# Kernel tuning notes

Measured on AMD Instinct MI355X. Metric: run time of the kernel, lower is better.

## Reference

```python
"""Bidirectional hybrid encoder trunk: DEPTH post-norm (DeepNorm) residual layers.

Each layer:
  z = x @ w_in  (one combined input projection, columns partitioned into head groups)
  head group A (8 heads): multi-head latent attention (DeepSeek-V3 style) with low-rank
      compressed q and kv, RMSNorm on the latents, decoupled rotary key shared over heads,
      dense bidirectional softmax attention swept over 128-query blocks.
  head group B (8 channel blocks): Griffin recurrent branch: centred width-4 depthwise
      conv -> bidirectional RG-LRU (separate gates / decay per direction, summed),
      multiplied by a GeLU gate branch.
  y = concat(A, B) @ w_out;  x = LN(alpha * x + y)
  x = LN(alpha * x + relu(x @ w_up)^2 @ w_down)

Inputs: x (BATCH, SEQ, D_MODEL) float32, positions (BATCH, SEQ) int32, per-layer
parameters stacked on a leading DEPTH axis. Output: (BATCH, SEQ, D_MODEL).
"""
import jax
import jax.numpy as jnp
from jax import lax

D_MODEL = 2048
BATCH = 8
SEQ = 4096
DEPTH = 4

ATTN_HEADS = 8
QK_NOPE_DIM = 128
QK_ROPE_DIM = 64
QK_HEAD_DIM = QK_NOPE_DIM + QK_ROPE_DIM
V_HEAD_DIM = 128
Q_LORA_RANK = 512
KV_LORA_RANK = 512
ATTN_WIDTH = ATTN_HEADS * V_HEAD_DIM
ROPE_THETA = 10000.0
Q_BLOCK = 128

LRU_WIDTH = D_MODEL - ATTN_WIDTH
LRU_BLOCKS = 8
LRU_BLOCK_DIM = LRU_WIDTH // LRU_BLOCKS
LRU_C = 8.0
CONV_WIDTH = 4
CONV_LEFT = 2
N_DIRS = 2

D_FF = 4 * D_MODEL

LN_EPS = 1e-5
RMS_EPS = 1e-6
DEEPNORM_ALPHA = (2.0 * DEPTH) ** 0.25
DEEPNORM_BETA = (8.0 * DEPTH) ** -0.25

IN_WIDTH = Q_LORA_RANK + KV_LORA_RANK + QK_ROPE_DIM + 2 * LRU_WIDTH
SPLIT_POINTS = (
    Q_LORA_RANK,
    Q_LORA_RANK + KV_LORA_RANK,
    Q_LORA_RANK + KV_LORA_RANK + QK_ROPE_DIM,
    Q_LORA_RANK + KV_LORA_RANK + QK_ROPE_DIM + LRU_WIDTH,
)


def layer_norm(x, g, b):
    xf = x.astype(jnp.float32)
    mu = jnp.mean(xf, axis=-1, keepdims=True)
    xc = xf - mu
    var = jnp.mean(xc * xc, axis=-1, keepdims=True)
    return (xc * lax.rsqrt(var + LN_EPS) * g.astype(jnp.float32) + b.astype(jnp.float32)).astype(x.dtype)


def rms_norm(x, g):
    xf = x.astype(jnp.float32)
    ms = jnp.mean(xf * xf, axis=-1, keepdims=True)
    return (xf * lax.rsqrt(ms + RMS_EPS) * g.astype(jnp.float32)).astype(x.dtype)


def rope_tables(positions):
    inv_freq = ROPE_THETA ** (-jnp.arange(0, QK_ROPE_DIM, 2, dtype=jnp.float32) / QK_ROPE_DIM)
    ang = positions.astype(jnp.float32)[..., None] * inv_freq
    return jnp.cos(ang), jnp.sin(ang)


def apply_rotary(x, cos, sin):
    xf = x.astype(jnp.float32)
    x1, x2 = jnp.split(xf, 2, axis=-1)
    return jnp.concatenate([x1 * cos - x2 * sin, x2 * cos + x1 * sin], axis=-1).astype(x.dtype)


def mla_heads(c_q, c_kv, k_pe, cos, sin, q_norm_g, kv_norm_g, w_uq, w_ukv):
    B, S, _ = c_q.shape
    q = (rms_norm(c_q, q_norm_g) @ w_uq).reshape(B, S, ATTN_HEADS, QK_HEAD_DIM)
    q_nope, q_pe = jnp.split(q, [QK_NOPE_DIM], axis=-1)
    q_pe = apply_rotary(q_pe, cos[:, :, None, :], sin[:, :, None, :])
    q = jnp.concatenate([q_nope, q_pe], axis=-1)
    kv = (rms_norm(c_kv, kv_norm_g) @ w_ukv).reshape(B, S, ATTN_HEADS, QK_NOPE_DIM + V_HEAD_DIM)
    k_nope, v = jnp.split(kv, [QK_NOPE_DIM], axis=-1)
    k_pe = apply_rotary(k_pe, cos, sin)
    k = jnp.concatenate(
        [k_nope, jnp.broadcast_to(k_pe[:, :, None, :], (B, S, ATTN_HEADS, QK_ROPE_DIM))], axis=-1)
    scale = QK_HEAD_DIM ** -0.5
    n_blk = S // Q_BLOCK
    q_blocks = q.reshape(B, n_blk, Q_BLOCK, ATTN_HEADS, QK_HEAD_DIM).transpose(1, 0, 2, 3, 4)

    def attend_block(qb):
        s = jnp.einsum('bqhd,bkhd->bhqk', qb, k).astype(jnp.float32) * scale
        p = jax.nn.softmax(s, axis=-1).astype(v.dtype)
        return jnp.einsum('bhqk,bkhd->bqhd', p, v)

    o = lax.map(attend_block, q_blocks)
    return o.transpose(1, 0, 2, 3, 4).reshape(B, S, ATTN_WIDTH)


def centred_depthwise_conv(x, w, b):
    S = x.shape[1]
    xp = jnp.pad(x, ((0, 0), (CONV_LEFT, CONV_WIDTH - 1 - CONV_LEFT), (0, 0)))
    y = xp[:, 0:S] * w[0]
    for tap in range(1, CONV_WIDTH):
        y = y + xp[:, tap:tap + S] * w[tap]
    return y + b


def lru_combine(left, right):
    a1, b1 = left
    a2, b2 = right
    return a1 * a2, a2 * b1 + b2


def rg_lru_bidirectional(x, w_a, b_a, w_i, b_i, lam):
    B, S, W = x.shape
    xf = x.astype(jnp.float32)
    xb = xf.reshape(B, S, LRU_BLOCKS, LRU_BLOCK_DIM)
    outs = []
    for d in range(N_DIRS):
        r = jax.nn.sigmoid(jnp.einsum('bshi,hij->bshj', xb, w_a[d].astype(jnp.float32))
                           + b_a[d].astype(jnp.float32)).reshape(B, S, W)
        i = jax.nn.sigmoid(jnp.einsum('bshi,hij->bshj', xb, w_i[d].astype(jnp.float32))
                           + b_i[d].astype(jnp.float32)).reshape(B, S, W)
        log_a = -LRU_C * r * jax.nn.softplus(-lam[d].astype(jnp.float32))
        a = jnp.exp(log_a)
        u = jnp.sqrt(-jnp.expm1(2.0 * log_a)) * (i * xf)
        _, h = lax.associative_scan(lru_combine, (a, u), axis=1, reverse=(d == 1))
        outs.append(h)
    return (outs[0] + outs[1]).astype(x.dtype)


def setup_inputs(seed: int = 0) -> dict:
    key = jax.random.key(seed)
    ks = jax.random.split(key, 28)

    def normal(k, shape, std):
        return jax.random.normal(k, shape, jnp.float32) * std

    x = normal(ks[0], (BATCH, SEQ, D_MODEL), 1.0)
    offs = jax.random.randint(ks[1], (BATCH, 1), 0, SEQ, dtype=jnp.int32)
    positions = (jnp.arange(SEQ, dtype=jnp.int32)[None, :] + offs).astype(jnp.int32)
    ln_in_g = 1.0 + normal(ks[2], (D_MODEL,), 0.01)
    ln_in_b = normal(ks[3], (D_MODEL,), 0.01)

    w_in = normal(ks[4], (DEPTH, D_MODEL, IN_WIDTH), D_MODEL ** -0.5)
    q_norm_g = 1.0 + normal(ks[5], (DEPTH, Q_LORA_RANK), 0.01)
    kv_norm_g = 1.0 + normal(ks[6], (DEPTH, KV_LORA_RANK), 0.01)
    w_uq = normal(ks[7], (DEPTH, Q_LORA_RANK, ATTN_HEADS * QK_HEAD_DIM), Q_LORA_RANK ** -0.5)
    kv_col_scale = jnp.tile(jnp.concatenate([jnp.ones((QK_NOPE_DIM,), jnp.float32),
                                             jnp.full((V_HEAD_DIM,), DEEPNORM_BETA, jnp.float32)]),
                            ATTN_HEADS)
    w_ukv = normal(ks[8], (DEPTH, KV_LORA_RANK, ATTN_HEADS * (QK_NOPE_DIM + V_HEAD_DIM)),
                   KV_LORA_RANK ** -0.5) * kv_col_scale

    conv_w = normal(ks[9], (DEPTH, CONV_WIDTH, LRU_WIDTH), CONV_WIDTH ** -0.5)
    conv_b = normal(ks[10], (DEPTH, LRU_WIDTH), 0.01)
    rg_w_a = normal(ks[11], (DEPTH, N_DIRS, LRU_BLOCKS, LRU_BLOCK_DIM, LRU_BLOCK_DIM), LRU_BLOCK_DIM ** -0.5)
    rg_b_a = normal(ks[12], (DEPTH, N_DIRS, LRU_BLOCKS, LRU_BLOCK_DIM), 0.01)
    rg_w_i = normal(ks[13], (DEPTH, N_DIRS, LRU_BLOCKS, LRU_BLOCK_DIM, LRU_BLOCK_DIM), LRU_BLOCK_DIM ** -0.5)
    rg_b_i = normal(ks[14], (DEPTH, N_DIRS, LRU_BLOCKS, LRU_BLOCK_DIM), 0.01)
    a_c = jax.random.uniform(ks[15], (DEPTH, N_DIRS, LRU_WIDTH), jnp.float32, 0.9, 0.999)
    s = a_c ** (1.0 / LRU_C)
    rg_lambda = jnp.log(s) - jnp.log1p(-s)

    w_out = normal(ks[16], (DEPTH, D_MODEL, D_MODEL), D_MODEL ** -0.5 * DEEPNORM_BETA)
    ln1_g = 1.0 + normal(ks[17], (DEPTH, D_MODEL), 0.01)
    ln1_b = normal(ks[18], (DEPTH, D_MODEL), 0.01)
    w_up = normal(ks[19], (DEPTH, D_MODEL, D_FF), D_MODEL ** -0.5)
    w_down = normal(ks[20], (DEPTH, D_FF, D_MODEL), D_FF ** -0.5 * DEEPNORM_BETA)
    ln2_g = 1.0 + normal(ks[21], (DEPTH, D_MODEL), 0.01)
    ln2_b = normal(ks[22], (DEPTH, D_MODEL), 0.01)
    return {
        'x': x, 'positions': positions, 'ln_in_g': ln_in_g, 'ln_in_b': ln_in_b,
        'w_in': w_in, 'q_norm_g': q_norm_g, 'kv_norm_g': kv_norm_g, 'w_uq': w_uq, 'w_ukv': w_ukv,
        'conv_w': conv_w, 'conv_b': conv_b, 'rg_w_a': rg_w_a, 'rg_b_a': rg_b_a,
        'rg_w_i': rg_w_i, 'rg_b_i': rg_b_i, 'rg_lambda': rg_lambda,
        'w_out': w_out, 'ln1_g': ln1_g, 'ln1_b': ln1_b,
        'w_up': w_up, 'w_down': w_down, 'ln2_g': ln2_g, 'ln2_b': ln2_b,
    }


def reference(x, positions, ln_in_g, ln_in_b, w_in, q_norm_g, kv_norm_g, w_uq, w_ukv,
              conv_w, conv_b, rg_w_a, rg_b_a, rg_w_i, rg_b_i, rg_lambda,
              w_out, ln1_g, ln1_b, w_up, w_down, ln2_g, ln2_b):
    cos, sin = rope_tables(positions)
    h = layer_norm(x, ln_in_g, ln_in_b)
    for l in range(DEPTH):
        z = h @ w_in[l]
        c_q, c_kv, k_pe, x_lru, g_lru = jnp.split(z, SPLIT_POINTS, axis=-1)
        y_attn = mla_heads(c_q, c_kv, k_pe, cos, sin, q_norm_g[l], kv_norm_g[l], w_uq[l], w_ukv[l])
        x_conv = centred_depthwise_conv(x_lru, conv_w[l], conv_b[l])
        y_lru = jax.nn.gelu(g_lru) * rg_lru_bidirectional(
            x_conv, rg_w_a[l], rg_b_a[l], rg_w_i[l], rg_b_i[l], rg_lambda[l])
        y = jnp.concatenate([y_attn, y_lru], axis=-1) @ w_out[l]
        h = layer_norm(DEEPNORM_ALPHA * h + y, ln1_g[l], ln1_b[l])
        f = jnp.square(jax.nn.relu(h @ w_up[l])) @ w_down[l]
        h = layer_norm(DEEPNORM_ALPHA * h + f, ln2_g[l], ln2_b[l])
    return h
```

## Files before the change

### kernel.hip

```cpp
#include <hip/hip_runtime.h>
#include <hip/hip_cooperative_groups.h>
#include <cstdio>
#include <cstdint>
namespace cg = cooperative_groups;
#ifndef REP_THIN
#define REP_THIN 0
#endif
#ifndef REP_ATT
#define REP_ATT 0
#endif

#define LAS __attribute__((address_space(3)))
typedef unsigned short bf16_t;
typedef short bf16x8 __attribute__((ext_vector_type(8)));
typedef short s16x4 __attribute__((ext_vector_type(4)));
typedef float f32x4 __attribute__((ext_vector_type(4)));
typedef float f32x2 __attribute__((ext_vector_type(2)));
typedef float f32x16 __attribute__((ext_vector_type(16)));
typedef unsigned u32x4 __attribute__((ext_vector_type(4)));
typedef unsigned u32x2 __attribute__((ext_vector_type(2)));

constexpr int M_ = 32768, DM = 2048, SEQ = 4096, NBATCH = 8, DEPTH = 4;
constexpr int NIN = 3136, NINP = 3328, DFF = 8192;
constexpr float ALPHA = 1.6817928305074290f;
constexpr float LN_EPS = 1e-5f, RMS_EPS = 1e-6f;
constexpr size_t MiB = 1ull << 20;
constexpr size_t WS_HB = 0;
constexpr size_t WS_W = 128 * MiB;
constexpr size_t W_IN = WS_W, W_UQ = W_IN + (size_t)NINP * 2048 * 2, W_UKV = W_UQ + 1536ull * 512 * 2, W_G = W_UKV + 2048ull * 512 * 2,
                 W_OUT = W_G + 8ull * 512 * 128 * 2, W_UP = W_OUT + 2048ull * 2048 * 2, W_DN = W_UP + 8192ull * 2048 * 2, W_END = W_DN + 8192ull * 2048 * 2;
static_assert(W_END <= 218 * MiB, "weights region");
constexpr size_t WS_COS = 218 * MiB, WS_SIN = 222 * MiB, WS_SP = 226 * MiB;
constexpr size_t WS_BIG = 228 * MiB;
constexpr size_t WS_F = WS_BIG;
constexpr size_t WS_GG = WS_BIG, WS_XC = WS_BIG + 64 * MiB, WS_YCAT = WS_BIG + 128 * MiB, WS_SSQ = WS_BIG + 256 * MiB, WS_KPE = WS_BIG + 258 * MiB,
                 WS_CQ = WS_BIG + 262 * MiB, WS_CKV = WS_BIG + 294 * MiB, WS_XL = WS_BIG + 326 * MiB, WS_AU = WS_BIG + 262 * MiB  ,
                 WS_Q = WS_BIG + 518 * MiB, WS_KV = WS_BIG + 614 * MiB, WS_PH = WS_BIG + 742 * MiB, WS_END = WS_BIG + 750 * MiB;
static_assert(WS_END <= 1024 * MiB, "workspace");

struct Params { const float* in[23]; float* out; unsigned char* ws; };

__device__ __forceinline__ int otid() { int t = threadIdx.x; asm volatile("" : "+v"(t)); return t; }
__device__ __forceinline__ unsigned cvt_pk_bf16(float lo, float hi) { unsigned r; asm volatile("v_cvt_pk_bf16_f32 %0, %1, %2" : "=v"(r) : "v"(lo), "v"(hi)); return r; }
__device__ __forceinline__ float bf_lo(unsigned w) { return __uint_as_float(w << 16); }
__device__ __forceinline__ float bf_hi(unsigned w) { return __uint_as_float(w & 0xffff0000u); }
__device__ __forceinline__ float sigmoidf_(float x) { return __builtin_amdgcn_rcpf(1.0f + __builtin_amdgcn_exp2f(-1.4426950408889634f * x)); }
__device__ __forceinline__ float gelu_tanh(float x) { const float z = 0.7978845608028654f * (x + 0.044715f * x * x * x); return x * sigmoidf_(2.0f * z); }
__device__ __forceinline__ u32x4 pack8(const f32x4 a, const f32x4 b) { u32x4 w; w.x = cvt_pk_bf16(a[0], a[1]); w.y = cvt_pk_bf16(a[2], a[3]); w.z = cvt_pk_bf16(b[0], b[1]); w.w = cvt_pk_bf16(b[2], b[3]); return w; }

namespace pg8 {
constexpr int BM = 256, BK = 64, HALF = 128, HTB = HALF * BK * 2, STAGE_BYTES = 8 * HTB, NXCD = 8, WGM = 8;
__host__ __device__ __forceinline__ int lds_byte(int r, int c) { const int st = (r >> 4) * 2 + (c >> 5), rr = r & 15, cc = c & 31, ob = rr * 64 + cc * 2; return st * 1024 + (ob ^ (((ob >> 9) & 1) << 5)); }
__host__ __device__ __forceinline__ void stage_rc(int b, int& R, int& C) { const int st = b / 1024, sb = b % 1024, swz = sb ^ (((sb >> 9) & 1) << 5); R = (st >> 1) * 16 + swz / 64; C = (st & 1) * 32 + (swz % 64) / 2; }
__host__ __device__ __forceinline__ int perm32(int rho) { const int n = rho >> 4, i = rho & 15; return 8 * (i >> 2) + 4 * n + (i & 3); }

struct Unit { int pm, pn, z; };
struct Order {
    int nM, nN, nZ, per, G, c;
    const char* A; const char* B; size_t a_pm, a_z, b_pn, b_z; int lda, ldb, K;
    __device__ __forceinline__ bool next(int i, Unit& u) const {
        const long L = (long)i * G + c; if (L >= (long)per * nZ) return false;
        u.z = (int)(L / per); int wgid = (int)(L % per);
        { const int q = per / NXCD, r = per % NXCD, xcd = wgid % NXCD, off = wgid / NXCD; wgid = (xcd < r ? xcd * (q + 1) : r * (q + 1) + (xcd - r) * q) + off; }
        const int nig = WGM * nN, gid = wgid / nig, fm = gid * WGM, gsz = (nM - fm) < WGM ? (nM - fm) : WGM;
        u.pm = fm + ((wgid % nig) % gsz); u.pn = (wgid % nig) / gsz; return true;
    }
    __device__ __forceinline__ const char* aptr(const Unit& u) const { return A + (size_t)u.pm * a_pm + (size_t)u.z * a_z; }
    __device__ __forceinline__ const char* bptr(const Unit& u) const { return B + (size_t)u.pn * b_pn + (size_t)u.z * b_z; }
};
__device__ __forceinline__ Order make_order(const void* A, int lda, const void* Bt, int ldb, int Mrows, int N, int K) {
    Order o; o.nM = Mrows / BM; o.nN = N / BM; o.nZ = 1; o.per = o.nM * o.nN; o.G = gridDim.x; o.c = blockIdx.x;
    o.A = (const char*)A; o.B = (const char*)Bt; o.a_pm = (size_t)BM * lda * 2; o.a_z = 0; o.b_pn = (size_t)BM * ldb * 2; o.b_z = 0; o.lda = lda; o.ldb = ldb; o.K = K; return o;
}

template <class Epi>
__device__ __forceinline__ void gemm_phase(LAS unsigned char* lds, const Order& S, const Epi& E) {
    const int tid = otid(), wid = __builtin_amdgcn_readfirstlane(tid >> 6), lane = tid & 63, wr = wid >> 2, wc = wid & 3, fr = lane & 15, fq = lane >> 4;
    const int nt = S.K / BK;
    unsigned voffA[2], voffB[2];
#pragma unroll
    for (int i = 0; i < 2; ++i) { int R, C; stage_rc(tid * 16 + i * 8192, R, C); const int Rb = Epi::PERM ? ((R & ~31) + perm32(R & 31)) : R;
        voffA[i] = (unsigned)(R * S.lda + C) * 2u; voffB[i] = (unsigned)(Rb * S.ldb + C) * 2u; }
    const size_t kstep = (size_t)(BK * 2);
    const size_t hstepA = (size_t)HALF * S.lda * 2, hstepB = (size_t)HALF * S.ldb * 2;
    const unsigned ldsw = (unsigned)wid * 1024u;
    const int aoff = lds_byte(wr * 64 + fr, fq * 8), boff = lds_byte(wc * 32 + fr, fq * 8);
#define PG8_SA(b, h) (((b) * 2 + (h)) * HTB)
#define PG8_SB(b, h) ((4 + (b) * 2 + (h)) * HTB)
#define PG8_STAGE(bufoff, gbase, voff) do { _Pragma("unroll") for (int _i = 0; _i < 2; ++_i) \
        __builtin_amdgcn_global_load_lds((const unsigned*)((const char*)(gbase) + (voff)[_i]), (LAS unsigned*)(lds + (bufoff) + ldsw + _i * 8192), 16, 0, 0); } while (0)
#define PG8_LDA(dst, b, h) do { _Pragma("unroll") for (int m = 0; m < 4; ++m) _Pragma("unroll") for (int k = 0; k < 2; ++k) dst[m][k] = *(const LAS bf16x8*)(lds + PG8_SA(b, h) + aoff + m * 2048 + k * 1024); } while (0)
#define PG8_LDB(dst, b, h) do { _Pragma("unroll") for (int n = 0; n < 2; ++n) _Pragma("unroll") for (int k = 0; k < 2; ++k) dst[n][k] = *(const LAS bf16x8*)(lds + PG8_SB(b, h) + boff + n * 2048 + k * 1024); } while (0)
#define PG8_MMA(ai, bj, At, Bt) do { __builtin_amdgcn_s_setprio(1); _Pragma("unroll") for (int m = 0; m < 4; ++m) _Pragma("unroll") for (int n = 0; n < 2; ++n) _Pragma("unroll") for (int k = 0; k < 2; ++k) \
        acc[ai][bj][m][n] = __builtin_amdgcn_mfma_f32_16x16x32_bf16(Bt[n][k], At[m][k], acc[ai][bj][m][n], 0, 0, 0); __builtin_amdgcn_s_setprio(0); } while (0)
#define PG8_WAIT_V(n) asm volatile("s_waitcnt vmcnt(" #n ")" ::: "memory")
#define PG8_WAIT_L(n) asm volatile("s_waitcnt lgkmcnt(" #n ")" ::: "memory")
#define PG8_BAR __builtin_amdgcn_s_barrier()
#define PG8_SCHED __builtin_amdgcn_sched_barrier(0)
    Unit cur, nxt; int ui = 0;
    if (!S.next(0, cur)) return;
    f32x4 acc[2][2][4][2];
#pragma unroll
    for (int a = 0; a < 2; ++a)
#pragma unroll
        for (int b = 0; b < 2; ++b)
#pragma unroll
            for (int m = 0; m < 4; ++m)
#pragma unroll
                for (int n = 0; n < 2; ++n) acc[a][b][m][n] = (f32x4){0.f, 0.f, 0.f, 0.f};
    bf16x8 At[4][2], B0[2][2], B1[2][2];
    const char* cA = S.aptr(cur); const char* cB = S.bptr(cur);
    PG8_STAGE(PG8_SB(0, 0), cB, voffB); PG8_STAGE(PG8_SA(0, 0), cA, voffA); PG8_STAGE(PG8_SB(0, 1), cB + hstepB, voffB); PG8_STAGE(PG8_SA(0, 1), cA + hstepA, voffA);
    if (wr == 1) PG8_BAR;
    PG8_WAIT_V(4); PG8_BAR;
    PG8_STAGE(PG8_SB(1, 0), cB + kstep, voffB); PG8_STAGE(PG8_SA(1, 0), cA + kstep, voffA); PG8_STAGE(PG8_SB(1, 1), cB + hstepB + kstep, voffB);
    PG8_WAIT_V(6); PG8_BAR;
    for (;;) {
        const bool has_next = S.next(ui + 1, nxt);
        const char* nA = has_next ? S.aptr(nxt) : cA; const char* nB = has_next ? S.bptr(nxt) : cB;
        for (int t = 0; t < nt; t += 2) {
            const bool last = (t == nt - 2);
            const char* a1 = cA + (size_t)(t + 1) * kstep;
            const char* a2 = last ? nA : cA + (size_t)(t + 2) * kstep; const char* b2 = last ? nB : cB + (size_t)(t + 2) * kstep;
            const char* a3 = a2 + kstep; const char* b3 = b2 + kstep;
            PG8_LDB(B0, 0, 0); PG8_SCHED; PG8_LDA(At, 0, 0); PG8_STAGE(PG8_SA(1, 1), a1 + hstepA, voffA);
            PG8_WAIT_L(8); PG8_BAR; PG8_WAIT_L(0); PG8_MMA(0, 0, At, B0); PG8_BAR; PG8_SCHED;
            PG8_LDB(B1, 0, 1); PG8_STAGE(PG8_SB(0, 0), b2, voffB);
            PG8_BAR; PG8_WAIT_L(0); PG8_MMA(0, 1, At, B1); PG8_BAR;
            PG8_LDA(At, 0, 1); PG8_STAGE(PG8_SA(0, 0), a2, voffA);
            PG8_BAR; PG8_WAIT_L(0); PG8_MMA(1, 0, At, B0); PG8_BAR; PG8_SCHED;
            PG8_STAGE(PG8_SB(0, 1), b2 + hstepB, voffB);
            PG8_WAIT_V(6); PG8_BAR; PG8_MMA(1, 1, At, B1); PG8_BAR;
            PG8_LDB(B0, 1, 0); PG8_SCHED; PG8_LDA(At, 1, 0); PG8_STAGE(PG8_SA(0, 1), a2 + hstepA, voffA);
            PG8_WAIT_L(8); PG8_BAR; PG8_WAIT_L(0); PG8_MMA(0, 0, At, B0); PG8_BAR; PG8_SCHED;
            PG8_LDB(B1, 1, 1); PG8_STAGE(PG8_SB(1, 0), b3, voffB);
            PG8_BAR; PG8_WAIT_L(0); PG8_MMA(0, 1, At, B1); PG8_BAR;
            PG8_LDA(At, 1, 1); PG8_STAGE(PG8_SA(1, 0), a3, voffA);
            PG8_BAR; PG8_WAIT_L(0); PG8_MMA(1, 0, At, B0); PG8_BAR; PG8_SCHED;
            PG8_STAGE(PG8_SB(1, 1), b3 + hstepB, voffB);
            PG8_WAIT_V(6); PG8_BAR; PG8_MMA(1, 1, At, B1); PG8_BAR;
        }
        E(acc, cur, wr, wc, fr, fq);
        if (!has_next) break;
#pragma unroll
        for (int a = 0; a < 2; ++a)
#pragma unroll
            for (int b = 0; b < 2; ++b)
#pragma unroll
                for (int m = 0; m < 4; ++m)
#pragma unroll
                    for (int n = 0; n < 2; ++n) acc[a][b][m][n] = (f32x4){0.f, 0.f, 0.f, 0.f};
        cur = nxt; cA = nA; cB = nB; ++ui;
    }
    PG8_WAIT_V(0);
    if (wr == 0) PG8_BAR;
    PG8_BAR;
#undef PG8_SA
#undef PG8_SB
#undef PG8_STAGE
#undef PG8_LDA
#undef PG8_LDB
#undef PG8_MMA
#undef PG8_WAIT_V
#undef PG8_WAIT_L
#undef PG8_BAR
#undef PG8_SCHED
}
}
using pg8::Unit;
typedef f32x4 Acc[2][2][4][2];

struct EpiIn {
    static constexpr bool PERM = true;
    bf16_t *cq, *ckv, *xl, *gg, *kpe; float* ssq; const float *cosT, *sinT;
    __device__ __forceinline__ void operator()(const Acc& acc, const Unit& u, int wr, int wc, int fr, int fq) const {
        const int row0 = u.pm * 256 + wr * 64 + fr, pn = u.pn;
        if (pn < 4) {
            bf16_t* base = (pn < 2 ? cq : ckv); const int col0 = (pn & 1) * 256 + wc * 32 + 8 * fq;
#pragma unroll
            for (int ai = 0; ai < 2; ++ai)
#pragma unroll
                for (int m = 0; m < 4; ++m) { const int row = row0 + ai * 128 + m * 16; float s = 0.f;
#pragma unroll
                    for (int bj = 0; bj < 2; ++bj) { const f32x4 v0 = acc[ai][bj][m][0], v1 = acc[ai][bj][m][1];
                        s += (v0[0] * v0[0] + v0[1] * v0[1]) + (v0[2] * v0[2] + v0[3] * v0[3]) + (v1[0] * v1[0] + v1[1] * v1[1]) + (v1[2] * v1[2] + v1[3] * v1[3]);
                        *(u32x4*)(base + (size_t)row * 512 + col0 + bj * 128) = pack8(v0, v1); }
                    s += __shfl_xor(s, 16); s += __shfl_xor(s, 32);
                    if (fq == 0) ssq[(size_t)row * 16 + pn * 4 + wc] = s; }
        } else if (pn < 8) {
            const int col0 = (pn - 4) * 256 + wc * 32 + 8 * fq;
#pragma unroll
            for (int ai = 0; ai < 2; ++ai)
#pragma unroll
                for (int m = 0; m < 4; ++m) { const int row = row0 + ai * 128 + m * 16;
#pragma unroll
                    for (int bj = 0; bj < 2; ++bj) *(u32x4*)(xl + (size_t)row * 1024 + col0 + bj * 128) = pack8(acc[ai][bj][m][0], acc[ai][bj][m][1]); }
        } else if (pn < 12) {
            const int col0 = (pn - 8) * 256 + wc * 32 + 8 * fq;
#pragma unroll
            for (int ai = 0; ai < 2; ++ai)
#pragma unroll
                for (int m = 0; m < 4; ++m) { const int row = row0 + ai * 128 + m * 16;
#pragma unroll
                    for (int bj = 0; bj < 2; ++bj) { f32x4 v0 = acc[ai][bj][m][0], v1 = acc[ai][bj][m][1];
#pragma unroll
                        for (int j = 0; j < 4; ++j) { v0[j] = gelu_tanh(v0[j]); v1[j] = gelu_tanh(v1[j]); }
                        *(u32x4*)(gg + (size_t)row * 1024 + col0 + bj * 128) = pack8(v0, v1); } }
        } else if (wc == 0) {
#pragma unroll
            for (int ai = 0; ai < 2; ++ai)
#pragma unroll
                for (int m = 0; m < 4; ++m) { const int row = row0 + ai * 128 + m * 16;
                    const f32x4 c0 = *(const f32x4*)(cosT + (size_t)row * 32 + 8 * fq), c1 = *(const f32x4*)(cosT + (size_t)row * 32 + 8 * fq + 4);
                    const f32x4 s0 = *(const f32x4*)(sinT + (size_t)row * 32 + 8 * fq), s1 = *(const f32x4*)(sinT + (size_t)row * 32 + 8 * fq + 4);
                    const f32x4 a0 = acc[ai][0][m][0], a1 = acc[ai][0][m][1], b0 = acc[ai][1][m][0], b1 = acc[ai][1][m][1];
                    *(u32x4*)(kpe + (size_t)row * 64 + 8 * fq) = pack8(a0 * c0 - b0 * s0, a1 * c1 - b1 * s1);
                    *(u32x4*)(kpe + (size_t)row * 64 + 32 + 8 * fq) = pack8(b0 * c0 + a0 * s0, b1 * c1 + a1 * s1); }
        }
    }
};
__device__ __forceinline__ float row_rstd(const float* ssq8) { const f32x4 a = *(const f32x4*)ssq8, b = *(const f32x4*)(ssq8 + 4);
    const float s = ((a[0] + a[1]) + (a[2] + a[3])) + ((b[0] + b[1]) + (b[2] + b[3])); return __builtin_amdgcn_rsqf(s * (1.0f / 512.0f) + RMS_EPS); }
struct EpiQ {
    static constexpr bool PERM = true;
    bf16_t* q; const float* ssq; const float *cosT, *sinT;
    __device__ __forceinline__ void operator()(const Acc& acc, const Unit& u, int wr, int wc, int fr, int fq) const {
        const int row0 = u.pm * 256 + wr * 64 + fr, pn = u.pn;
        if (pn < 4) {
            const int col0 = pn * 256 + wc * 32 + 8 * fq;
#pragma unroll
            for (int ai = 0; ai < 2; ++ai)
#pragma unroll
                for (int m = 0; m < 4; ++m) { const int row = row0 + ai * 128 + m * 16; const float rs = row_rstd(ssq + (size_t)row * 16);
#pragma unroll
                    for (int bj = 0; bj < 2; ++bj) *(u32x4*)(q + (size_t)row * 1536 + col0 + bj * 128) = pack8(acc[ai][bj][m][0] * rs, acc[ai][bj][m][1] * rs); }
        } else {
            const int head = 4 * (pn - 4) + wc;
#pragma unroll
            for (int ai = 0; ai < 2; ++ai)
#pragma unroll
                for (int m = 0; m < 4; ++m) { const int row = row0 + ai * 128 + m * 16; const float rs = row_rstd(ssq + (size_t)row * 16);
                    const f32x4 c0 = *(const f32x4*)(cosT + (size_t)row * 32 + 8 * fq), c1 = *(const f32x4*)(cosT + (size_t)row * 32 + 8 * fq + 4);
                    const f32x4 s0 = *(const f32x4*)(sinT + (size_t)row * 32 + 8 * fq), s1 = *(const f32x4*)(sinT + (size_t)row * 32 + 8 * fq + 4);
                    const f32x4 a0 = acc[ai][0][m][0] * rs, a1 = acc[ai][0][m][1] * rs, b0 = acc[ai][1][m][0] * rs, b1 = acc[ai][1][m][1] * rs;
                    *(u32x4*)(q + (size_t)row * 1536 + 1024 + head * 64 + 8 * fq) = pack8(a0 * c0 - b0 * s0, a1 * c1 - b1 * s1);
                    *(u32x4*)(q + (size_t)row * 1536 + 1024 + head * 64 + 32 + 8 * fq) = pack8(b0 * c0 + a0 * s0, b1 * c1 + a1 * s1); }
        }
    }
};
struct EpiKV {
    static constexpr bool PERM = true;
    bf16_t* kv; const float* ssq;
    __device__ __forceinline__ void operator()(const Acc& acc, const Unit& u, int wr, int wc, int fr, int fq) const {
        const int row0 = u.pm * 256 + wr * 64 + fr, col0 = u.pn * 256 + wc * 32 + 8 * fq;
#pragma unroll
        for (int ai = 0; ai < 2; ++ai)
#pragma unroll
            for (int m = 0; m < 4; ++m) { const int row = row0 + ai * 128 + m * 16; const float rs = row_rstd(ssq + (size_t)row * 16 + 8);
#pragma unroll
                for (int bj = 0; bj < 2; ++bj) *(u32x4*)(kv + (size_t)row * 2048 + col0 + bj * 128) = pack8(acc[ai][bj][m][0] * rs, acc[ai][bj][m][1] * rs); }
    }
};
struct EpiGate {
    static constexpr bool PERM = true;
    unsigned* au; const bf16_t* xc; const float *ba, *bi, *sp;
    __device__ __forceinline__ void operator()(const Acc& acc, const Unit& u, int wr, int wc, int fr, int fq) const {
        const int row0 = u.pm * 256 + wr * 64 + fr, d = u.pn, ch0 = u.z * 128 + wc * 32 + 8 * fq;
        unsigned* aud = au + (size_t)d * M_ * 1024;
#pragma unroll
        for (int n = 0; n < 2; ++n) {
            const int ch = ch0 + 4 * n;
            const f32x4 bav = *(const f32x4*)(ba + d * 1024 + ch), biv = *(const f32x4*)(bi + d * 1024 + ch), spv = *(const f32x4*)(sp + d * 1024 + ch) * (-8.0f * 1.4426950408889634f);
#pragma unroll
            for (int ai = 0; ai < 2; ++ai)
#pragma unroll
                for (int m = 0; m < 4; ++m) { const int row = row0 + ai * 128 + m * 16;
                    const u32x2 xw = *(const u32x2*)(xc + (size_t)row * 1024 + ch);
                    const float xv[4] = {bf_lo(xw.x), bf_hi(xw.x), bf_lo(xw.y), bf_hi(xw.y)};
                    u32x4 o;
#pragma unroll
                    for (int j = 0; j < 4; ++j) {
                        const float r = sigmoidf_(acc[ai][0][m][n][j] + bav[j]);
                        const float ig = sigmoidf_(acc[ai][1][m][n][j] + biv[j]);
                        const float a = __builtin_amdgcn_exp2f(r * spv[j]);
                        const float oma = 1.0f - a;
                        const float uu = __builtin_amdgcn_sqrtf(oma * (1.0f + a)) * ig * xv[j];
                        o[j] = cvt_pk_bf16(oma, uu); }
                    *(u32x4*)(aud + (size_t)row * 1024 + ch) = o; }
        }
    }
};
struct EpiRes {
    static constexpr bool PERM = false;
    float* out;
    __device__ __forceinline__ void operator()(const Acc& acc, const Unit& u, int wr, int wc, int fr, int fq) const {
        const int row0 = u.pm * 256 + wr * 64 + fr, col0 = u.pn * 256 + wc * 32 + 4 * fq;
#pragma unroll
        for (int ai = 0; ai < 2; ++ai)
#pragma unroll
            for (int m = 0; m < 4; ++m) { float* rowp = out + (size_t)(row0 + ai * 128 + m * 16) * 2048 + col0;
#pragma unroll
                for (int bj = 0; bj < 2; ++bj)
#pragma unroll
                    for (int n = 0; n < 2; ++n) { const f32x4 h = *(const f32x4*)(rowp + bj * 128 + n * 16); *(f32x4*)(rowp + bj * 128 + n * 16) = h * ALPHA + acc[ai][bj][m][n]; }
                asm volatile("" ::: "memory"); }
    }
};
struct EpiUp {
    static constexpr bool PERM = true;
    bf16_t* f;
    __device__ __forceinline__ void operator()(const Acc& acc, const Unit& u, int wr, int wc, int fr, int fq) const {
        const int row0 = u.pm * 256 + wr * 64 + fr, col0 = u.pn * 256 + wc * 32 + 8 * fq;
#pragma unroll
        for (int ai = 0; ai < 2; ++ai)
#pragma unroll
            for (int m = 0; m < 4; ++m) { const int row = row0 + ai * 128 + m * 16;
#pragma unroll
                for (int bj = 0; bj < 2; ++bj) { f32x4 v0 = acc[ai][bj][m][0], v1 = acc[ai][bj][m][1];
#pragma unroll
                    for (int j = 0; j < 4; ++j) { const float a = fmaxf(v0[j], 0.f), b = fmaxf(v1[j], 0.f); v0[j] = a * a; v1[j] = b * b; }
                    *(u32x4*)(f + (size_t)row * 8192 + col0 + bj * 128) = pack8(v0, v1); } }
    }
};

namespace att {
constexpr int NW = 8, QBLK = 32, KVBLK = 64;
constexpr float SCALE = 0.07216878364870323f;
constexpr float THR = 8.f;
#ifndef ATT_SDEPTH
#define ATT_SDEPTH 1
#endif
constexpr int SDEPTH = ATT_SDEPTH;
constexpr int SHM_V = KVBLK * 128 * 2, SHM_K = KVBLK * 128 * 2, SHM_R = KVBLK * 64 * 2;
constexpr int OFF_V = 0, OFF_K = 2 * SHM_V, OFF_R = OFF_K + 2 * SHM_K, OFF_WS = OFF_R + 2 * SHM_R, OFF_QR = OFF_WS + NW * 64 * 4, SHM_ATTN = OFF_QR + 256 * 128;
#define KSWZ(row, colB) ((row) * 256 + ((colB) ^ (((row) & 7) << 4)))
#define RSWZ(row, colB) ((row) * 128 + ((colB) ^ (((row) & 7) << 4)))
#define SBAR() __builtin_amdgcn_sched_barrier(0)
__device__ __forceinline__ int crow(int r, int hi) { return (r & 3) + 8 * (r >> 2) + 4 * hi; }
__device__ __forceinline__ void partialSM(f32x16& p0, f32x16& p1, float& m_reg, float& mn, float& alpha) {
    constexpr float C = SCALE * 1.4426950408889634f;
    float pmax = p0[0];
#pragma unroll
    for (int r = 1; r < 16; ++r) pmax = fmaxf(pmax, p0[r]);
#pragma unroll
    for (int r = 0; r < 16; ++r) pmax = fmaxf(pmax, p1[r]);
    { auto rr = __builtin_amdgcn_permlane32_swap(__float_as_uint(pmax), __float_as_uint(pmax), false, false);
      pmax = fmaxf(__uint_as_float(rr[0]), __uint_as_float(rr[1])); }
    if (__builtin_expect(__all(pmax - m_reg <= THR / SCALE), 1)) { mn = m_reg; alpha = 1.f; }
    else { mn = fmaxf(m_reg, pmax); alpha = __builtin_amdgcn_exp2f((m_reg - mn) * C); m_reg = mn; }
    const float mnC = -mn * C;
#pragma unroll
    for (int r = 0; r < 16; ++r) p0[r] = fmaf(p0[r], C, mnC);
#pragma unroll
    for (int r = 0; r < 16; ++r) p1[r] = fmaf(p1[r], C, mnC);
#pragma unroll
    for (int r = 0; r < 16; ++r) p0[r] = __builtin_amdgcn_exp2f(p0[r]);
}
__device__ __forceinline__ void finishSM(f32x16& p0, f32x16& p1, float alpha, float& l_reg, bf16x8& pa0, bf16x8& pa1, bf16x8& pa2, bf16x8& pa3) {
#pragma unroll
    for (int r = 0; r < 16; ++r) p1[r] = __builtin_amdgcn_exp2f(p1[r]);
    float ps = 0;
#pragma unroll
    for (int r = 0; r < 16; ++r) ps += p0[r];
#pragma unroll
    for (int r = 0; r < 16; ++r) ps += p1[r];
    { auto rr = __builtin_amdgcn_permlane32_swap(__float_as_uint(ps), __float_as_uint(ps), false, false);
      ps = __uint_as_float(rr[0]) + __uint_as_float(rr[1]); }
    l_reg = l_reg * alpha + ps;
#define PK4(P, BASE, OUT) do { unsigned a0 = cvt_pk_bf16(P[BASE + 0], P[BASE + 1]), a1 = cvt_pk_bf16(P[BASE + 2], P[BASE + 3]);   \
    unsigned b0 = cvt_pk_bf16(P[BASE + 4], P[BASE + 5]), b1 = cvt_pk_bf16(P[BASE + 6], P[BASE + 7]);                              \
    auto r0 = __builtin_amdgcn_permlane32_swap(a0, b0, false, false); auto r1 = __builtin_amdgcn_permlane32_swap(a1, b1, false, false); \
    u32x4 w = {r0[0], r1[0], r0[1], r1[1]}; OUT = *reinterpret_cast<bf16x8*>(&w); } while (0)
    PK4(p0, 0, pa0); PK4(p0, 8, pa1); PK4(p1, 0, pa2); PK4(p1, 8, pa3);
#undef PK4
}
__device__ __forceinline__ void qkt(f32x16& p0, f32x16& p1, const char* Ks, const char* Rs, const bf16x8* qr, const char* Qrl, int r32, int hi) {
    p0 = f32x16{}; p1 = f32x16{};
#pragma unroll
    for (int d0 = 0; d0 < 8; ++d0) { const int cb = (d0 * 16 + hi * 8) * 2;
        const bf16x8 b0 = *reinterpret_cast<const bf16x8*>(Ks + KSWZ(r32, cb));
        const bf16x8 b1 = *reinterpret_cast<const bf16x8*>(Ks + KSWZ(32 + r32, cb));
        p0 = __builtin_amdgcn_mfma_f32_32x32x16_bf16(b0, qr[d0], p0, 0, 0, 0);
        p1 = __builtin_amdgcn_mfma_f32_32x32x16_bf16(b1, qr[d0], p1, 0, 0, 0); }
#pragma unroll
    for (int d0 = 0; d0 < 4; ++d0) { const int cb = (d0 * 16 + hi * 8) * 2;
        const bf16x8 b0 = *reinterpret_cast<const bf16x8*>(Rs + RSWZ(r32, cb));
        const bf16x8 b1 = *reinterpret_cast<const bf16x8*>(Rs + RSWZ(32 + r32, cb));
        const bf16x8 qv = *reinterpret_cast<const bf16x8*>(Qrl + (cb ^ ((r32 & 7) << 4)));
        p0 = __builtin_amdgcn_mfma_f32_32x32x16_bf16(b0, qv, p0, 0, 0, 0);
        p1 = __builtin_amdgcn_mfma_f32_32x32x16_bf16(b1, qv, p1, 0, 0, 0); }
}
__device__ __forceinline__ int v_st(int k, int c) { const int kk = (k & ~0xC) | ((k & 4) << 1) | ((k & 8) >> 1); return ((kk >> 3) * 4 + (c >> 5)) * 512 + ((kk & 7) * 32 + (c & 31)) * 2; }
__device__ __forceinline__ int v_rd_base(int lane) { return ((lane & 3) << 3) | (((lane >> 2) & 3) << 6) | (((lane >> 4) & 1) << 5) | (((lane >> 5) & 1) << 8); }
constexpr int v_rd_off(int d0, int ks, int half) { return d0 * 512 + ks * 4096 + half * 2048; }
template <int OFF> __device__ __forceinline__ s16x4 tr_read(int vb) {
    s16x4 r; asm volatile("ds_read_b64_tr_b16 %0, %1 offset:%2" : "=&v"(r) : "v"(vb), "i"(OFF) : "memory"); return r;
}
template <int D0> __device__ __forceinline__ void pv_one(f32x16& od, int vb, bf16x8 pa0, bf16x8 pa1, bf16x8 pa2, bf16x8 pa3) {
    const s16x4 l0 = tr_read<v_rd_off(D0, 0, 0)>(vb), h0 = tr_read<v_rd_off(D0, 0, 1)>(vb), l1 = tr_read<v_rd_off(D0, 1, 0)>(vb), h1 = tr_read<v_rd_off(D0, 1, 1)>(vb);
    const s16x4 l2 = tr_read<v_rd_off(D0, 2, 0)>(vb), h2 = tr_read<v_rd_off(D0, 2, 1)>(vb), l3 = tr_read<v_rd_off(D0, 3, 0)>(vb), h3 = tr_read<v_rd_off(D0, 3, 1)>(vb);
    asm volatile("s_waitcnt lgkmcnt(0)" ::: "memory"); SBAR();
#define PK(L, H) (bf16x8){L[0], L[1], L[2], L[3], H[0], H[1], H[2], H[3]}
    od = __builtin_amdgcn_mfma_f32_32x32x16_bf16(pa0, PK(l0, h0), od, 0, 0, 0);
    od = __builtin_amdgcn_mfma_f32_32x32x16_bf16(pa1, PK(l1, h1), od, 0, 0, 0);
    od = __builtin_amdgcn_mfma_f32_32x32x16_bf16(pa2, PK(l2, h2), od, 0, 0, 0);
    od = __builtin_amdgcn_mfma_f32_32x32x16_bf16(pa3, PK(l3, h3), od, 0, 0, 0);
#undef PK
}
__device__ __forceinline__ void pv_d0(f32x16* o, int vb, bf16x8 pa0, bf16x8 pa1, bf16x8 pa2, bf16x8 pa3) {
    pv_one<0>(o[0], vb, pa0, pa1, pa2, pa3); pv_one<1>(o[1], vb, pa0, pa1, pa2, pa3); pv_one<2>(o[2], vb, pa0, pa1, pa2, pa3); pv_one<3>(o[3], vb, pa0, pa1, pa2, pa3);
}
__device__ __forceinline__ void attn_unit(const bf16_t* __restrict__ Qn, const bf16_t* __restrict__ Qr, const bf16_t* __restrict__ Kh, const bf16_t* __restrict__ Rh,
                                          bf16_t* __restrict__ Ob, int seq, char* lds) {
    const int tid = otid(), wid = tid >> 6, lane = tid & 63, r32 = lane & 31, hi = lane >> 5;
    char* V_lds = lds + OFF_V; char* K_lds = lds + OFF_K; char* R_lds = lds + OFF_R;
    float* ws = (float*)(lds + OFF_WS) + wid * 64; float* li_l = ws; float* al_l = ws + 32;
    float m_reg = -1e30f, l_reg = 0; f32x16 o[4] = {}; bf16x8 qr[8];
    char* Qrl = lds + OFF_QR + (wid * QBLK + r32) * 128;
    {
        const bf16_t* Qw = Qn + (size_t)(wid * QBLK + r32) * 1536 + hi * 8;
#pragma unroll
        for (int d0 = 0; d0 < 8; ++d0) qr[d0] = *reinterpret_cast<const bf16x8*>(Qw + d0 * 16);
        const bf16_t* Qw2 = Qr + (size_t)(wid * QBLK + r32) * 1536 + hi * 8;
#pragma unroll
        for (int d0 = 0; d0 < 4; ++d0) { const bf16x8 t = *reinterpret_cast<const bf16x8*>(Qw2 + d0 * 16); *reinterpret_cast<bf16x8*>(Qrl + (((d0 * 16 + hi * 8) * 2) ^ ((r32 & 7) << 4))) = t; }
    }
    const int sr = tid >> 4, sc = (tid & 15) * 8, vst0 = v_st(sr, sc), vst1 = v_st(32 + sr, sc);
    const int rr_ = tid >> 3, rc = (tid & 7) * 8;
    const int vb0 = (int)(uintptr_t)V_lds + v_rd_base(lane);
    struct { bf16x8 vs0, vs1, ks0, ks1, rs; } sr_[SDEPTH];
#define SLOAD(i, k0) do { sr_[i].vs0 = *(const bf16x8*)(&Kh[(size_t)((k0) + sr) * 2048 + 128 + sc]); sr_[i].vs1 = *(const bf16x8*)(&Kh[(size_t)((k0) + 32 + sr) * 2048 + 128 + sc]); \
    sr_[i].ks0 = *(const bf16x8*)(&Kh[(size_t)((k0) + sr) * 2048 + sc]); sr_[i].ks1 = *(const bf16x8*)(&Kh[(size_t)((k0) + 32 + sr) * 2048 + sc]); \
    sr_[i].rs = *(const bf16x8*)(&Rh[(size_t)((k0) + rr_) * 64 + rc]); } while (0)
#define SWRITE(b, i) do { *(bf16x8*)(V_lds + (b) * SHM_V + vst0) = sr_[i].vs0;          \
    *(bf16x8*)(V_lds + (b) * SHM_V + vst1) = sr_[i].vs1; const int kc = sc * 2;               \
    *(bf16x8*)(K_lds + (b) * SHM_K + KSWZ(sr, kc)) = sr_[i].ks0;                       \
    *(bf16x8*)(K_lds + (b) * SHM_K + KSWZ(32 + sr, kc)) = sr_[i].ks1;                  \
    *(bf16x8*)(R_lds + (b) * SHM_R + RSWZ(rr_, rc * 2)) = sr_[i].rs; } while (0)
#define SWAIT() do { if constexpr (SDEPTH == 2) asm volatile("s_waitcnt vmcnt(5)" ::: "memory"); else asm volatile("s_waitcnt vmcnt(0)" ::: "memory"); } while (0)
#define RESC(a) do { if (__any((a) < 1.f)) { if (hi == 0) al_l[r32] = (a); asm volatile("s_waitcnt lgkmcnt(0)" ::: "memory"); \
    _Pragma("unroll") for (int d = 0; d < 4; ++d) _Pragma("unroll") for (int r = 0; r < 16; ++r) o[d][r] *= al_l[crow(r, hi)]; } } while (0)
    f32x16 pA0, pA1, pB0, pB1; float mnA, mnB, alA, alB; bf16x8 pa0, pa1, pa2, pa3; const int NT = seq / KVBLK;
    constexpr int SE = 0, SO = SDEPTH - 1;
    SLOAD(SE, 0); asm volatile("s_waitcnt vmcnt(0)" ::: "memory"); SWRITE(0, SE); __syncthreads();
    qkt(pA0, pA1, K_lds, R_lds, qr, Qrl, r32, hi); partialSM(pA0, pA1, m_reg, mnA, alA);
    SLOAD(SO, KVBLK); if constexpr (SDEPTH == 2) { if (2 < NT) SLOAD(SE, 2 * KVBLK); }
    SWAIT(); SWRITE(1, SO); __syncthreads();
    for (int j = 1; j + 1 < NT; j += 2) {
        SBAR(); qkt(pB0, pB1, K_lds + SHM_K, R_lds + SHM_R, qr, Qrl, r32, hi);
        finishSM(pA0, pA1, alA, l_reg, pa0, pa1, pa2, pa3); SBAR();
        SLOAD(SO, (j + SDEPTH) * KVBLK); SBAR();
        pv_d0(o, vb0, pa0, pa1, pa2, pa3); partialSM(pB0, pB1, m_reg, mnB, alB);
        __syncthreads(); SWAIT(); SWRITE(0, SE);
        RESC(alB); __syncthreads();
        SBAR(); qkt(pA0, pA1, K_lds, R_lds, qr, Qrl, r32, hi);
        finishSM(pB0, pB1, alB, l_reg, pa0, pa1, pa2, pa3); SBAR();
        if (SDEPTH == 1 || j + 3 < NT) SLOAD(SE, (j + 1 + SDEPTH) * KVBLK); SBAR();
        pv_d0(o, vb0 + (int)SHM_V, pa0, pa1, pa2, pa3); partialSM(pA0, pA1, m_reg, mnA, alA);
        __syncthreads(); SWAIT(); SWRITE(1, SO);
        RESC(alA); __syncthreads();
    }
    SBAR(); qkt(pB0, pB1, K_lds + SHM_K, R_lds + SHM_R, qr, Qrl, r32, hi);
    finishSM(pA0, pA1, alA, l_reg, pa0, pa1, pa2, pa3); SBAR();
    pv_d0(o, vb0, pa0, pa1, pa2, pa3); partialSM(pB0, pB1, m_reg, mnB, alB);
    __syncthreads(); RESC(alB);
    finishSM(pB0, pB1, alB, l_reg, pa0, pa1, pa2, pa3); SBAR();
    pv_d0(o, vb0 + (int)SHM_V, pa0, pa1, pa2, pa3);
    if (hi == 0) li_l[r32] = l_reg; asm volatile("s_waitcnt lgkmcnt(0)" ::: "memory");
    float rli[16];
#pragma unroll
    for (int r = 0; r < 16; ++r) rli[r] = __builtin_amdgcn_rcpf(li_l[crow(r, hi)]);
    bf16_t* Ow = Ob + (size_t)(wid * QBLK) * 2048;
#pragma unroll
    for (int r = 0; r < 16; ++r) { const int orow = crow(r, hi);
#pragma unroll
        for (int d0 = 0; d0 < 4; ++d0) Ow[(size_t)orow * 2048 + d0 * 32 + r32] = (bf16_t)(cvt_pk_bf16(o[d0][r] * rli[r], 0.f) & 0xffffu); }
#undef SLOAD
#undef SWRITE
#undef SWAIT
#undef RESC
}
}

__device__ __forceinline__ void ln_rows(const float* src, float* dstf, bf16_t* dstb, const float* g, const float* b) {
    const int tid_ = otid(), lane = tid_ & 63, wave = tid_ >> 6;
    for (int row = blockIdx.x * 8 + wave; row < M_; row += gridDim.x * 8) {
        const float* s = src + (size_t)row * 2048; f32x4 v[8]; float sum = 0.f;
#pragma unroll
        for (int i = 0; i < 8; ++i) { v[i] = *(const f32x4*)(s + i * 256 + lane * 4); sum += (v[i][0] + v[i][1]) + (v[i][2] + v[i][3]); }
#pragma unroll
        for (int o = 32; o >= 1; o >>= 1) sum += __shfl_xor(sum, o);
        const float mu = sum * (1.0f / 2048.0f); float q = 0.f;
#pragma unroll
        for (int i = 0; i < 8; ++i) { v[i] = v[i] - mu; q += (v[i][0] * v[i][0] + v[i][1] * v[i][1]) + (v[i][2] * v[i][2] + v[i][3] * v[i][3]); }
#pragma unroll
        for (int o = 32; o >= 1; o >>= 1) q += __shfl_xor(q, o);
        const float rstd = 1.0f / sqrtf(q * (1.0f / 2048.0f) + LN_EPS);
#pragma unroll
        for (int i = 0; i < 8; ++i) { const int c = i * 256 + lane * 4; const f32x4 gv = *(const f32x4*)(g + c), bv = *(const f32x4*)(b + c);
            const f32x4 y = v[i] * rstd * gv + bv; *(f32x4*)(dstf + (size_t)row * 2048 + c) = y;
            u32x2 w; w.x = cvt_pk_bf16(y[0], y[1]); w.y = cvt_pk_bf16(y[2], y[3]); *(u32x2*)(dstb + (size_t)row * 2048 + c) = w; }
    }
}
__device__ __forceinline__ int colmap(int mode, int n) {
    if (mode == 0) { if (n < 1024) return n; if (n < 2048) return 1088 + (n - 1024); if (n < 3072) return 2112 + (n - 2048);
        const int t = n - 3072, bj = t >> 7, r = t & 127; return r < 32 ? 1024 + bj * 32 + r : -1; }
    if (mode == 1) { if (n < 1024) return (n >> 7) * 192 + (n & 127);
        const int t = n - 1024, tile = t >> 8, bj = (t >> 7) & 1, wc = (t >> 5) & 3, i = t & 31; return (4 * tile + wc) * 192 + 128 + bj * 32 + i; }
    return n;
}
__device__ __forceinline__ void cvt_tile(const float* W, int ldw, bf16_t* Bt, int ldb, int n0, int k0, int mode, const float* kscale, float* T) {
    const int tid = otid(), n4 = (tid & 31) * 4, kq = tid >> 5, src = colmap(mode, n0 + n4);
    f32x4 v[8];
#pragma unroll
    for (int i = 0; i < 8; ++i) { const int kk = kq + 16 * i; v[i] = src >= 0 ? *(const f32x4*)(W + (size_t)(k0 + kk) * ldw + src) : (f32x4){0.f, 0.f, 0.f, 0.f}; }
    if (kscale) {
#pragma unroll
        for (int i = 0; i < 8; ++i) v[i] = v[i] * kscale[k0 + kq + 16 * i]; }
#pragma unroll
    for (int i = 0; i < 8; ++i)
#pragma unroll
        for (int j = 0; j < 4; ++j) T[(n4 + j) * 129 + kq + 16 * i] = v[i][j];
    __syncthreads();
    { const int n2 = tid >> 2, ks = (tid & 3) * 32; const float* t = T + n2 * 129 + ks; bf16_t* dst = Bt + (size_t)(n0 + n2) * ldb + k0 + ks;
#pragma unroll
      for (int i = 0; i < 4; ++i) { u32x4 w; w.x = cvt_pk_bf16(t[i * 8 + 0], t[i * 8 + 1]); w.y = cvt_pk_bf16(t[i * 8 + 2], t[i * 8 + 3]); w.z = cvt_pk_bf16(t[i * 8 + 4], t[i * 8 + 5]); w.w = cvt_pk_bf16(t[i * 8 + 6], t[i * 8 + 7]);
          *(u32x4*)(dst + i * 8) = w; } }
    __syncthreads();
}
__device__ __forceinline__ void convert_weights(const Params& p, int l, float* T) {
    unsigned char* ws = p.ws;
    constexpr int T0 = 26 * 16, T1 = T0 + 12 * 4, T2 = T1 + 16 * 4, T3 = T2 + 32, T4 = T3 + 16 * 16, T5 = T4 + 64 * 16, T6 = T5 + 16 * 64;
    for (int t = blockIdx.x; t < T6; t += gridDim.x) {
        if (t < T0) { const int nt = t % 26, kt = t / 26; cvt_tile(p.in[4] + (size_t)l * 2048 * NIN, NIN, (bf16_t*)(ws + W_IN), 2048, nt * 128, kt * 128, 0, nullptr, T); }
        else if (t < T1) { const int u = t - T0, nt = u % 12, kt = u / 12; cvt_tile(p.in[7] + (size_t)l * 512 * 1536, 1536, (bf16_t*)(ws + W_UQ), 512, nt * 128, kt * 128, 1, p.in[5] + l * 512, T); }
        else if (t < T2) { const int u = t - T1, nt = u % 16, kt = u / 16; cvt_tile(p.in[8] + (size_t)l * 512 * 2048, 2048, (bf16_t*)(ws + W_UKV), 512, nt * 128, kt * 128, 2, p.in[6] + l * 512, T); }
        else if (t < T3) { const int mat = t - T2, gate = mat & 1, h = (mat >> 1) & 7, d = mat >> 4;
            cvt_tile((gate ? p.in[13] : p.in[11]) + ((size_t)((l * 2 + d) * 8 + h)) * 128 * 128, 128, (bf16_t*)(ws + W_G) + (size_t)(h * 512 + d * 256 + gate * 128) * 128, 128, 0, 0, 2, nullptr, T); }
        else if (t < T4) { const int u = t - T3, nt = u % 16, kt = u / 16; cvt_tile(p.in[16] + (size_t)l * 2048 * 2048, 2048, (bf16_t*)(ws + W_OUT), 2048, nt * 128, kt * 128, 2, nullptr, T); }
        else if (t < T5) { const int u = t - T4, nt = u % 64, kt = u / 64; cvt_tile(p.in[19] + (size_t)l * 2048 * 8192, 8192, (bf16_t*)(ws + W_UP), 2048, nt * 128, kt * 128, 2, nullptr, T); }
        else { const int u = t - T5, nt = u % 16, kt = u / 16; cvt_tile(p.in[20] + (size_t)l * 8192 * 2048, 2048, (bf16_t*)(ws + W_DN), 8192, nt * 128, kt * 128, 2, nullptr, T); }
    }
}
__device__ __forceinline__ void make_tables(const Params& p) {
    const int* pos = (const int*)p.in[1]; float* cosT = (float*)(p.ws + WS_COS); float* sinT = (float*)(p.ws + WS_SIN); float* sp = (float*)(p.ws + WS_SP);
    const int tid = otid();
    for (size_t i = (size_t)blockIdx.x * 512 + tid; i < (size_t)M_ * 32; i += (size_t)gridDim.x * 512) {
        const int row = (int)(i >> 5), k = (int)(i & 31); const float inv = powf(10000.0f, -(float)(2 * k) / 64.0f); const float ang = (float)pos[row] * inv;
        cosT[i] = cosf(ang); sinT[i] = sinf(ang); }
    for (int i = blockIdx.x * 512 + tid; i < DEPTH * 2 * 1024; i += gridDim.x * 512) { const float x = -p.in[15][i];
        sp[i] = fmaxf(x, 0.f) + log1pf(expf(-fabsf(x))); }
}
__device__ __forceinline__ void conv_phase(const Params& p, int l) {
    const bf16_t* xl = (const bf16_t*)(p.ws + WS_XL); bf16_t* xc = (bf16_t*)(p.ws + WS_XC);
    const float* cw = p.in[9] + (size_t)l * 4 * 1024; const float* cb = p.in[10] + (size_t)l * 1024;
    const int tid = otid();
    for (size_t i = (size_t)blockIdx.x * 512 + tid; i < (size_t)M_ * 128; i += (size_t)gridDim.x * 512) {
        const int row = (int)(i >> 7), c0 = (int)(i & 127) * 8, t = row & (SEQ - 1);
        float acc[8];
        { const f32x4 b0 = *(const f32x4*)(cb + c0), b1 = *(const f32x4*)(cb + c0 + 4); acc[0] = b0[0]; acc[1] = b0[1]; acc[2] = b0[2]; acc[3] = b0[3]; acc[4] = b1[0]; acc[5] = b1[1]; acc[6] = b1[2]; acc[7] = b1[3]; }
#pragma unroll
        for (int k = 0; k < 4; ++k) { const int tt = t - 2 + k; if (tt < 0 || tt >= SEQ) continue;
            const u32x4 xw = *(const u32x4*)(xl + (size_t)(row - 2 + k) * 1024 + c0);
            const f32x4 w0 = *(const f32x4*)(cw + k * 1024 + c0), w1 = *(const f32x4*)(cw + k * 1024 + c0 + 4);
            acc[0] += w0[0] * bf_lo(xw.x); acc[1] += w0[1] * bf_hi(xw.x); acc[2] += w0[2] * bf_lo(xw.y); acc[3] += w0[3] * bf_hi(xw.y);
            acc[4] += w1[0] * bf_lo(xw.z); acc[5] += w1[1] * bf_hi(xw.z); acc[6] += w1[2] * bf_lo(xw.w); acc[7] += w1[3] * bf_hi(xw.w); }
        u32x4 o; o.x = cvt_pk_bf16(acc[0], acc[1]); o.y = cvt_pk_bf16(acc[2], acc[3]); o.z = cvt_pk_bf16(acc[4], acc[5]); o.w = cvt_pk_bf16(acc[6], acc[7]);
        *(u32x4*)(xc + (size_t)row * 1024 + c0) = o;
    }
}
__device__ __forceinline__ void scan_local(const Params& p) {
    const unsigned* au = (const unsigned*)(p.ws + WS_AU); f32x4* ph = (f32x4*)(p.ws + WS_PH); const int tid = otid();
    for (int it = blockIdx.x; it < 2 * 8 * 64; it += gridDim.x) {
        const int c = it & 63, b = (it >> 6) & 7, d = it >> 9;
        const u32x2* src = (const u32x2*)(au + (size_t)d * M_ * 1024 + (size_t)(b * SEQ + c * 64) * 1024) + tid;
        float h0 = 0.f, h1 = 0.f, P0 = 1.f, P1 = 1.f;
#pragma unroll 16
        for (int s = 0; s < 64; ++s) { const int t = d ? 63 - s : s; const u32x2 w = src[(size_t)t * 512];
            const float a0 = 1.0f - bf_lo(w.x), a1 = 1.0f - bf_lo(w.y); h0 = a0 * h0 + bf_hi(w.x); h1 = a1 * h1 + bf_hi(w.y); P0 *= a0; P1 *= a1; }
        ph[(size_t)((d * 8 + b) * 64 + c) * 512 + tid] = (f32x4){P0, h0, P1, h1};
    }
}
__device__ __forceinline__ void scan_apply(const Params& p) {
    const unsigned* au = (const unsigned*)(p.ws + WS_AU); const f32x4* ph = (const f32x4*)(p.ws + WS_PH);
    const bf16_t* gg = (const bf16_t*)(p.ws + WS_GG); bf16_t* ycat = (bf16_t*)(p.ws + WS_YCAT); const int tid = otid();
    for (int it = blockIdx.x; it < 8 * 64; it += gridDim.x) {
        const int c = it & 63, b = it >> 6;
        float Hf0 = 0.f, Hf1 = 0.f, Hb0 = 0.f, Hb1 = 0.f;
        { const f32x4* pf = ph + (size_t)((0 * 8 + b) * 64) * 512 + tid;
          for (int c0 = 0; c0 < c; c0 += 8) { f32x4 e[8];
#pragma unroll
              for (int j = 0; j < 8; ++j) e[j] = (c0 + j < c) ? pf[(size_t)(c0 + j) * 512] : (f32x4){1.f, 0.f, 1.f, 0.f};
#pragma unroll
              for (int j = 0; j < 8; ++j) { Hf0 = e[j][0] * Hf0 + e[j][1]; Hf1 = e[j][2] * Hf1 + e[j][3]; } }
          const f32x4* pb = ph + (size_t)((1 * 8 + b) * 64) * 512 + tid;
          for (int c0 = 63; c0 > c; c0 -= 8) { f32x4 e[8];
#pragma unroll
              for (int j = 0; j < 8; ++j) e[j] = (c0 - j > c) ? pb[(size_t)(c0 - j) * 512] : (f32x4){1.f, 0.f, 1.f, 0.f};
#pragma unroll
              for (int j = 0; j < 8; ++j) { Hb0 = e[j][0] * Hb0 + e[j][1]; Hb1 = e[j][2] * Hb1 + e[j][3]; } } }
        const size_t r0 = (size_t)(b * SEQ + c * 64);
        const u32x2* s0 = (const u32x2*)(au + r0 * 1024) + tid; const u32x2* s1 = (const u32x2*)(au + (size_t)M_ * 1024 + r0 * 1024) + tid;
        const unsigned* gp = (const unsigned*)(gg + r0 * 1024) + tid; unsigned* yp = (unsigned*)(ycat + r0 * 2048 + 1024) + tid;
        float hf0[64], hf1[64];
#pragma unroll
        for (int t = 0; t < 64; ++t) { const u32x2 w = s0[(size_t)t * 512]; Hf0 = (1.0f - bf_lo(w.x)) * Hf0 + bf_hi(w.x); Hf1 = (1.0f - bf_lo(w.y)) * Hf1 + bf_hi(w.y); hf0[t] = Hf0; hf1[t] = Hf1; }
#pragma unroll
        for (int s = 0; s < 64; ++s) { const int t = 63 - s; const u32x2 w = s1[(size_t)t * 512]; Hb0 = (1.0f - bf_lo(w.x)) * Hb0 + bf_hi(w.x); Hb1 = (1.0f - bf_lo(w.y)) * Hb1 + bf_hi(w.y);
            const unsigned g = gp[(size_t)t * 512];
            yp[(size_t)t * 1024] = cvt_pk_bf16(bf_lo(g) * (hf0[t] + Hb0), bf_hi(g) * (hf1[t] + Hb1)); }
    }
}

__global__ void __launch_bounds__(512, 2) mega_fwd(Params p) {
    extern __shared__ __attribute__((aligned(16))) unsigned char lds[];
    cg::grid_group grid = cg::this_grid();
    unsigned char* ws = p.ws;
    LAS unsigned char* ldsl = (LAS unsigned char*)lds;
    bf16_t* hb = (bf16_t*)(ws + WS_HB);
    const float* cosT = (const float*)(ws + WS_COS); const float* sinT = (const float*)(ws + WS_SIN);

    for (int rep = 0; rep <= REP_THIN; ++rep) {
    make_tables(p);
    ln_rows(p.in[0], p.out, hb, p.in[2], p.in[3]);
    convert_weights(p, 0, (float*)lds);
    }
    grid.sync();

#pragma unroll 1
    for (int l = 0; l < DEPTH; ++l) {
        { pg8::Order S = pg8::make_order(hb, 2048, ws + W_IN, 2048, M_, NINP, 2048);
          EpiIn E{(bf16_t*)(ws + WS_CQ), (bf16_t*)(ws + WS_CKV), (bf16_t*)(ws + WS_XL), (bf16_t*)(ws + WS_GG), (bf16_t*)(ws + WS_KPE), (float*)(ws + WS_SSQ), cosT, sinT};
          pg8::gemm_phase(ldsl, S, E); }
        grid.sync();
        for (int rep = 0; rep <= REP_THIN; ++rep) conv_phase(p, l);
        { pg8::Order S = pg8::make_order(ws + WS_CQ, 512, ws + W_UQ, 512, M_, 1536, 512);
          EpiQ E{(bf16_t*)(ws + WS_Q), (const float*)(ws + WS_SSQ), cosT, sinT};
          pg8::gemm_phase(ldsl, S, E); }
        { pg8::Order S = pg8::make_order(ws + WS_CKV, 512, ws + W_UKV, 512, M_, 2048, 512);
          EpiKV E{(bf16_t*)(ws + WS_KV), (const float*)(ws + WS_SSQ)};
          pg8::gemm_phase(ldsl, S, E); }
        grid.sync();
        {
            const bf16_t* Q = (const bf16_t*)(ws + WS_Q); const bf16_t* KV = (const bf16_t*)(ws + WS_KV); const bf16_t* KPE = (const bf16_t*)(ws + WS_KPE); bf16_t* ycat = (bf16_t*)(ws + WS_YCAT);
            const int G = gridDim.x, bx = blockIdx.x;
            for (int rep = 0; rep <= REP_ATT; ++rep)
            for (int L = bx; L < 1024; L += G) {
                int pair, qb;
                if (G == 256) { const int i = L >> 8, c = L & 255, xcd = c & 7, j = c >> 3; pair = i * 16 + xcd * 2 + (j >> 4); qb = j & 15; } else { pair = L >> 4; qb = L & 15; }
                const int b = pair >> 3, h = pair & 7; const size_t row0 = (size_t)b * SEQ + (size_t)qb * 256;
                __syncthreads();
                att::attn_unit(Q + row0 * 1536 + h * 128, Q + row0 * 1536 + 1024 + h * 64, KV + (size_t)b * SEQ * 2048 + h * 256, KPE + (size_t)b * SEQ * 64, ycat + row0 * 2048 + h * 128, SEQ, (char*)lds);
            }
            __syncthreads();
        }
        { pg8::Order S = pg8::make_order(ws + WS_XC, 1024, ws + W_G, 128, M_, 512, 128);
          S.nZ = 8; S.a_z = 128 * 2; S.b_z = (size_t)512 * 128 * 2;
          EpiGate E{(unsigned*)(ws + WS_AU), (const bf16_t*)(ws + WS_XC), p.in[12] + (size_t)l * 2048, p.in[14] + (size_t)l * 2048, (const float*)(ws + WS_SP) + (size_t)l * 2048};
          pg8::gemm_phase(ldsl, S, E); }
        grid.sync();
        for (int rep = 0; rep <= REP_THIN; ++rep) scan_local(p);
        grid.sync();
        for (int rep = 0; rep <= REP_THIN; ++rep) scan_apply(p);
        grid.sync();
        { pg8::Order S = pg8::make_order(ws + WS_YCAT, 2048, ws + W_OUT, 2048, M_, 2048, 2048);
          EpiRes E{p.out}; pg8::gemm_phase(ldsl, S, E); }
        grid.sync();
        if (REP_THIN) ln_rows(p.out, (float*)(ws + WS_F), (bf16_t*)(ws + WS_F + 256 * MiB), p.in[17] + (size_t)l * 2048, p.in[18] + (size_t)l * 2048);
        ln_rows(p.out, p.out, hb, p.in[17] + (size_t)l * 2048, p.in[18] + (size_t)l * 2048);
        grid.sync();
        { pg8::Order S = pg8::make_order(hb, 2048, ws + W_UP, 2048, M_, DFF, 2048);
          EpiUp E{(bf16_t*)(ws + WS_F)}; pg8::gemm_phase(ldsl, S, E); }
        grid.sync();
        { pg8::Order S = pg8::make_order(ws + WS_F, 8192, ws + W_DN, 8192, M_, 2048, 8192);
          EpiRes E{p.out}; pg8::gemm_phase(ldsl, S, E); }
        grid.sync();
        if (REP_THIN) ln_rows(p.out, (float*)(ws + WS_F), (bf16_t*)(ws + WS_F + 256 * MiB), p.in[21] + (size_t)l * 2048, p.in[22] + (size_t)l * 2048);
        ln_rows(p.out, p.out, hb, p.in[21] + (size_t)l * 2048, p.in[22] + (size_t)l * 2048);
        if (l + 1 < DEPTH) { __syncthreads(); for (int rep = 0; rep <= REP_THIN; ++rep) convert_weights(p, l + 1, (float*)lds); grid.sync(); }
    }
}

extern "C" void kernel_launch(void* const* d_in, const int* in_sizes, int n_in, void* d_out, int out_size, void* d_ws, size_t ws_size, hipStream_t stream) {
    constexpr int LDS_BYTES = pg8::STAGE_BYTES;
    static int grid_blocks = 0;
    if (grid_blocks == 0) {
        if (n_in != 23 || in_sizes[0] != M_ * DM || out_size != M_ * DM || ws_size < WS_END) {
            fprintf(stderr, "kernel_launch: shape mismatch (n_in %d, in0 %d, out %d, ws %zu, need %zu)\n", n_in, n_in > 0 ? in_sizes[0] : -1, out_size, ws_size, (size_t)WS_END); grid_blocks = -1; return; }
        int dev = 0, cus = 0, per_cu = 0;
        hipGetDevice(&dev); hipDeviceGetAttribute(&cus, hipDeviceAttributeMultiprocessorCount, dev);
        if (hipFuncSetAttribute((const void*)mega_fwd, hipFuncAttributeMaxDynamicSharedMemorySize, LDS_BYTES) != hipSuccess) { fprintf(stderr, "kernel_launch: hipFuncSetAttribute failed\n"); grid_blocks = -1; return; }
        if (hipOccupancyMaxActiveBlocksPerMultiprocessor(&per_cu, (const void*)mega_fwd, 512, LDS_BYTES) != hipSuccess || per_cu < 1) { fprintf(stderr, "kernel_launch: occupancy query says %d\n", per_cu); per_cu = 1; }
        (void)hipGetLastError();
        grid_blocks = cus * 1;
    }
    if (grid_blocks < 0) return;
    Params p{};
    for (int i = 0; i < 23; ++i) p.in[i] = (const float*)d_in[i];
    p.out = (float*)d_out; p.ws = (unsigned char*)d_ws;
    void* args[] = {&p};
    hipError_t e = hipLaunchCooperativeKernel((const void*)mega_fwd, dim3(grid_blocks), dim3(512), args, LDS_BYTES, stream);
    if (e != hipSuccess) fprintf(stderr, "kernel_launch: cooperative launch failed: %s (grid %d)\n", hipGetErrorString(e), grid_blocks);
}
```

Baseline: 18.12 ms.

## Fold LayerNorm into GEMM epilogues via fixed-point atomic row statistics

Removes the standalone LayerNorm row passes and their grid syncs. Residual GEMM epilogues now apply the previous LayerNorm, write the un-normalised residual, and accumulate per-row sum and sum-of-squares with fixed-point 64-bit atomics. The next GEMM's epilogue corrects its output using column sums of the gamma-scaled weights and a beta-weighted bias term, computed by a new colsum pass. Weight conversion for the next layer is split into chunks placed in existing phases so its grid sync disappears. This adds atomics, a final LN pass and some precision risk from computing variance as E[x^2]-mu^2 and from applying LN after bf16 rounding of the activations.

```diff
diff --git a/kernel.hip b/kernel.hip
--- a/kernel.hip
+++ b/kernel.hip
@@ -3,12 +3,6 @@
 #include <cstdio>
 #include <cstdint>
 namespace cg = cooperative_groups;
-#ifndef REP_THIN
-#define REP_THIN 0
-#endif
-#ifndef REP_ATT
-#define REP_ATT 0
-#endif
 
 #define LAS __attribute__((address_space(3)))
 typedef unsigned short bf16_t;
@@ -31,7 +25,10 @@
                  W_OUT = W_G + 8ull * 512 * 128 * 2, W_UP = W_OUT + 2048ull * 2048 * 2, W_DN = W_UP + 8192ull * 2048 * 2, W_END = W_DN + 8192ull * 2048 * 2;
 static_assert(W_END <= 218 * MiB, "weights region");
 constexpr size_t WS_COS = 218 * MiB, WS_SIN = 222 * MiB, WS_SP = 226 * MiB;
-constexpr size_t WS_BIG = 228 * MiB;
+constexpr size_t WS_CSB = 226 * MiB + 65536;
+constexpr int CSB_L = 2 * 3328 + 2 * 8192, CSB_IN = 0, CSB_UP = 2 * 3328;
+constexpr size_t WS_ST = 227 * MiB;
+constexpr size_t WS_BIG = 232 * MiB;
 constexpr size_t WS_F = WS_BIG;
 constexpr size_t WS_GG = WS_BIG, WS_XC = WS_BIG + 64 * MiB, WS_YCAT = WS_BIG + 128 * MiB, WS_SSQ = WS_BIG + 256 * MiB, WS_KPE = WS_BIG + 258 * MiB,
                  WS_CQ = WS_BIG + 262 * MiB, WS_CKV = WS_BIG + 294 * MiB, WS_XL = WS_BIG + 326 * MiB, WS_AU = WS_BIG + 262 * MiB  ,
@@ -42,6 +39,13 @@
 
 __device__ __forceinline__ int otid() { int t = threadIdx.x; asm volatile("" : "+v"(t)); return t; }
 __device__ __forceinline__ unsigned cvt_pk_bf16(float lo, float hi) { unsigned r; asm volatile("v_cvt_pk_bf16_f32 %0, %1, %2" : "=v"(r) : "v"(lo), "v"(hi)); return r; }
+__device__ __forceinline__ float sum_fq(float x) {
+    auto a = __builtin_amdgcn_permlane16_swap(__float_as_uint(x), __float_as_uint(x), false, false); x = __uint_as_float(a[0]) + __uint_as_float(a[1]);
+    auto b = __builtin_amdgcn_permlane32_swap(__float_as_uint(x), __float_as_uint(x), false, false); return __uint_as_float(b[0]) + __uint_as_float(b[1]); }
+__device__ __forceinline__ float wave_sum(float x, int lane) {
+#pragma unroll
+    for (int o = 32; o >= 1; o >>= 1) x += __int_as_float(__builtin_amdgcn_ds_bpermute((lane ^ o) << 2, __float_as_int(x)));
+    return x; }
 __device__ __forceinline__ float bf_lo(unsigned w) { return __uint_as_float(w << 16); }
 __device__ __forceinline__ float bf_hi(unsigned w) { return __uint_as_float(w & 0xffff0000u); }
 __device__ __forceinline__ float sigmoidf_(float x) { return __builtin_amdgcn_rcpf(1.0f + __builtin_amdgcn_exp2f(-1.4426950408889634f * x)); }
@@ -170,11 +174,38 @@
 using pg8::Unit;
 typedef f32x4 Acc[2][2][4][2];
 
+typedef unsigned long long fix_t;
+__device__ __forceinline__ fix_t to_fix(float v) { return (fix_t)(long long)(v * 4294967296.0f); }
+__device__ __forceinline__ float from_fix(fix_t v) { return fmaf((float)(unsigned)v, 2.3283064365386963e-10f, (float)(int)(v >> 32)); }
+__device__ __forceinline__ void fix_add(fix_t* p, float v) { __hip_atomic_fetch_add(p, to_fix(v), __ATOMIC_RELAXED, __HIP_MEMORY_SCOPE_AGENT); }
+__device__ __forceinline__ f32x4 ld_fix4(const fix_t* p) { typedef unsigned long long u64x2 __attribute__((ext_vector_type(2))); const u64x2 a = *(const u64x2*)p, b = *(const u64x2*)(p + 2);
+    return (f32x4){from_fix(a.x), from_fix(a.y), from_fix(b.x), from_fix(b.y)}; }
+__device__ __forceinline__ void row_ln(const fix_t* st, int row, float& mu, float& rs) { const float s1 = from_fix(st[row]), s2 = from_fix(st[M_ + row]); mu = s1 * (1.0f / 2048.0f); rs = __builtin_amdgcn_rsqf(s2 * (1.0f / 2048.0f) - mu * mu + LN_EPS); }
+template <bool PERM>
+__device__ __forceinline__ void ln_correct(f32x4 (&acc)[2][2][4][2], const fix_t* st, const float* cs, const float* bw, int row0, int colbase) {
+    f32x4 c4[2][2], b4[2][2];
+#pragma unroll
+    for (int bj = 0; bj < 2; ++bj)
+#pragma unroll
+        for (int n = 0; n < 2; ++n) { const int col = colbase + bj * 128 + (PERM ? 4 * n : 16 * n); c4[bj][n] = *(const f32x4*)(cs + col); b4[bj][n] = *(const f32x4*)(bw + col); }
+#pragma unroll
+    for (int ai = 0; ai < 2; ++ai) { fix_t r1[4], r2[4];
+#pragma unroll
+        for (int m = 0; m < 4; ++m) { const int row = row0 + ai * 128 + m * 16; r1[m] = st[row]; r2[m] = st[M_ + row]; }
+#pragma unroll
+        for (int m = 0; m < 4; ++m) { const float mu = from_fix(r1[m]) * (1.0f / 2048.0f), rs = __builtin_amdgcn_rsqf(from_fix(r2[m]) * (1.0f / 2048.0f) - mu * mu + LN_EPS);
+#pragma unroll
+            for (int bj = 0; bj < 2; ++bj)
+#pragma unroll
+                for (int n = 0; n < 2; ++n) acc[ai][bj][m][n] = (acc[ai][bj][m][n] - c4[bj][n] * mu) * rs + b4[bj][n]; } }
+}
+
 struct EpiIn {
     static constexpr bool PERM = true;
-    bf16_t *cq, *ckv, *xl, *gg, *kpe; float* ssq; const float *cosT, *sinT;
-    __device__ __forceinline__ void operator()(const Acc& acc, const Unit& u, int wr, int wc, int fr, int fq) const {
+    bf16_t *cq, *ckv, *xl, *gg, *kpe; float* ssq; const float *cosT, *sinT; const fix_t* st; const float *cs, *bw;
+    __device__ __forceinline__ void operator()(Acc& acc, const Unit& u, int wr, int wc, int fr, int fq) const {
         const int row0 = u.pm * 256 + wr * 64 + fr, pn = u.pn;
+        ln_correct<true>(acc, st, cs, bw, row0, pn * 256 + wc * 32 + 8 * fq);
         if (pn < 4) {
             bf16_t* base = (pn < 2 ? cq : ckv); const int col0 = (pn & 1) * 256 + wc * 32 + 8 * fq;
 #pragma unroll
@@ -185,7 +216,7 @@
                     for (int bj = 0; bj < 2; ++bj) { const f32x4 v0 = acc[ai][bj][m][0], v1 = acc[ai][bj][m][1];
                         s += (v0[0] * v0[0] + v0[1] * v0[1]) + (v0[2] * v0[2] + v0[3] * v0[3]) + (v1[0] * v1[0] + v1[1] * v1[1]) + (v1[2] * v1[2] + v1[3] * v1[3]);
                         *(u32x4*)(base + (size_t)row * 512 + col0 + bj * 128) = pack8(v0, v1); }
-                    s += __shfl_xor(s, 16); s += __shfl_xor(s, 32);
+                    s = sum_fq(s);
                     if (fq == 0) ssq[(size_t)row * 16 + pn * 4 + wc] = s; }
         } else if (pn < 8) {
             const int col0 = (pn - 4) * 256 + wc * 32 + 8 * fq;
@@ -208,74 +239,87 @@
                         *(u32x4*)(gg + (size_t)row * 1024 + col0 + bj * 128) = pack8(v0, v1); } }
         } else if (wc == 0) {
 #pragma unroll
-            for (int ai = 0; ai < 2; ++ai)
+            for (int ai = 0; ai < 2; ++ai) { f32x4 c0[4], c1[4], s0[4], s1[4];
+#pragma unroll
+                for (int m = 0; m < 4; ++m) { const size_t t = (size_t)(row0 + ai * 128 + m * 16) * 32 + 8 * fq;
+                    c0[m] = *(const f32x4*)(cosT + t); c1[m] = *(const f32x4*)(cosT + t + 4); s0[m] = *(const f32x4*)(sinT + t); s1[m] = *(const f32x4*)(sinT + t + 4); }
 #pragma unroll
                 for (int m = 0; m < 4; ++m) { const int row = row0 + ai * 128 + m * 16;
-                    const f32x4 c0 = *(const f32x4*)(cosT + (size_t)row * 32 + 8 * fq), c1 = *(const f32x4*)(cosT + (size_t)row * 32 + 8 * fq + 4);
-                    const f32x4 s0 = *(const f32x4*)(sinT + (size_t)row * 32 + 8 * fq), s1 = *(const f32x4*)(sinT + (size_t)row * 32 + 8 * fq + 4);
                     const f32x4 a0 = acc[ai][0][m][0], a1 = acc[ai][0][m][1], b0 = acc[ai][1][m][0], b1 = acc[ai][1][m][1];
-                    *(u32x4*)(kpe + (size_t)row * 64 + 8 * fq) = pack8(a0 * c0 - b0 * s0, a1 * c1 - b1 * s1);
-                    *(u32x4*)(kpe + (size_t)row * 64 + 32 + 8 * fq) = pack8(b0 * c0 + a0 * s0, b1 * c1 + a1 * s1); }
+                    *(u32x4*)(kpe + (size_t)row * 64 + 8 * fq) = pack8(a0 * c0[m] - b0 * s0[m], a1 * c1[m] - b1 * s1[m]);
+                    *(u32x4*)(kpe + (size_t)row * 64 + 32 + 8 * fq) = pack8(b0 * c0[m] + a0 * s0[m], b1 * c1[m] + a1 * s1[m]); } }
         }
     }
 };
-__device__ __forceinline__ float row_rstd(const float* ssq8) { const f32x4 a = *(const f32x4*)ssq8, b = *(const f32x4*)(ssq8 + 4);
-    const float s = ((a[0] + a[1]) + (a[2] + a[3])) + ((b[0] + b[1]) + (b[2] + b[3])); return __builtin_amdgcn_rsqf(s * (1.0f / 512.0f) + RMS_EPS); }
+__device__ __forceinline__ void rows_rstd(const float* ssq8, int row0, float (&rs)[8]) {
+#pragma unroll
+    for (int h = 0; h < 2; ++h) { f32x4 a[4], b[4];
+#pragma unroll
+        for (int k = 0; k < 4; ++k) { const float* p = ssq8 + (size_t)(row0 + h * 128 + k * 16) * 16; a[k] = *(const f32x4*)p; b[k] = *(const f32x4*)(p + 4); }
+#pragma unroll
+        for (int k = 0; k < 4; ++k) { const float s = ((a[k][0] + a[k][1]) + (a[k][2] + a[k][3])) + ((b[k][0] + b[k][1]) + (b[k][2] + b[k][3])); rs[h * 4 + k] = __builtin_amdgcn_rsqf(s * (1.0f / 512.0f) + RMS_EPS); } }
+}
 struct EpiQ {
     static constexpr bool PERM = true;
     bf16_t* q; const float* ssq; const float *cosT, *sinT;
-    __device__ __forceinline__ void operator()(const Acc& acc, const Unit& u, int wr, int wc, int fr, int fq) const {
+    __device__ __forceinline__ void operator()(Acc& acc, const Unit& u, int wr, int wc, int fr, int fq) const {
         const int row0 = u.pm * 256 + wr * 64 + fr, pn = u.pn;
+        float rs[8]; rows_rstd(ssq, row0, rs);
         if (pn < 4) {
             const int col0 = pn * 256 + wc * 32 + 8 * fq;
 #pragma unroll
             for (int ai = 0; ai < 2; ++ai)
 #pragma unroll
-                for (int m = 0; m < 4; ++m) { const int row = row0 + ai * 128 + m * 16; const float rs = row_rstd(ssq + (size_t)row * 16);
-#pragma unroll
-                    for (int bj = 0; bj < 2; ++bj) *(u32x4*)(q + (size_t)row * 1536 + col0 + bj * 128) = pack8(acc[ai][bj][m][0] * rs, acc[ai][bj][m][1] * rs); }
+                for (int m = 0; m < 4; ++m) { const int row = row0 + ai * 128 + m * 16; const float r = rs[ai * 4 + m];
+#pragma unroll
+                    for (int bj = 0; bj < 2; ++bj) *(u32x4*)(q + (size_t)row * 1536 + col0 + bj * 128) = pack8(acc[ai][bj][m][0] * r, acc[ai][bj][m][1] * r); }
         } else {
             const int head = 4 * (pn - 4) + wc;
 #pragma unroll
-            for (int ai = 0; ai < 2; ++ai)
-#pragma unroll
-                for (int m = 0; m < 4; ++m) { const int row = row0 + ai * 128 + m * 16; const float rs = row_rstd(ssq + (size_t)row * 16);
-                    const f32x4 c0 = *(const f32x4*)(cosT + (size_t)row * 32 + 8 * fq), c1 = *(const f32x4*)(cosT + (size_t)row * 32 + 8 * fq + 4);
-                    const f32x4 s0 = *(const f32x4*)(sinT + (size_t)row * 32 + 8 * fq), s1 = *(const f32x4*)(sinT + (size_t)row * 32 + 8 * fq + 4);
-                    const f32x4 a0 = acc[ai][0][m][0] * rs, a1 = acc[ai][0][m][1] * rs, b0 = acc[ai][1][m][0] * rs, b1 = acc[ai][1][m][1] * rs;
-                    *(u32x4*)(q + (size_t)row * 1536 + 1024 + head * 64 + 8 * fq) = pack8(a0 * c0 - b0 * s0, a1 * c1 - b1 * s1);
-                    *(u32x4*)(q + (size_t)row * 1536 + 1024 + head * 64 + 32 + 8 * fq) = pack8(b0 * c0 + a0 * s0, b1 * c1 + a1 * s1); }
+            for (int kb = 0; kb < 4; ++kb) { f32x4 c0[2], c1[2], s0[2], s1[2];
+#pragma unroll
+                for (int j = 0; j < 2; ++j) { const int k = kb * 2 + j; const size_t t = (size_t)(row0 + (k >> 2) * 128 + (k & 3) * 16) * 32 + 8 * fq;
+                    c0[j] = *(const f32x4*)(cosT + t); c1[j] = *(const f32x4*)(cosT + t + 4); s0[j] = *(const f32x4*)(sinT + t); s1[j] = *(const f32x4*)(sinT + t + 4); }
+#pragma unroll
+                for (int j = 0; j < 2; ++j) { const int k = kb * 2 + j, ai = k >> 2, m = k & 3; const int row = row0 + ai * 128 + m * 16; const float r = rs[k];
+                    const f32x4 a0 = acc[ai][0][m][0] * r, a1 = acc[ai][0][m][1] * r, b0 = acc[ai][1][m][0] * r, b1 = acc[ai][1][m][1] * r;
+                    *(u32x4*)(q + (size_t)row * 1536 + 1024 + head * 64 + 8 * fq) = pack8(a0 * c0[j] - b0 * s0[j], a1 * c1[j] - b1 * s1[j]);
+                    *(u32x4*)(q + (size_t)row * 1536 + 1024 + head * 64 + 32 + 8 * fq) = pack8(b0 * c0[j] + a0 * s0[j], b1 * c1[j] + a1 * s1[j]); } }
         }
     }
 };
 struct EpiKV {
     static constexpr bool PERM = true;
     bf16_t* kv; const float* ssq;
-    __device__ __forceinline__ void operator()(const Acc& acc, const Unit& u, int wr, int wc, int fr, int fq) const {
+    __device__ __forceinline__ void operator()(Acc& acc, const Unit& u, int wr, int wc, int fr, int fq) const {
         const int row0 = u.pm * 256 + wr * 64 + fr, col0 = u.pn * 256 + wc * 32 + 8 * fq;
+        float rs[8]; rows_rstd(ssq + 8, row0, rs);
 #pragma unroll
         for (int ai = 0; ai < 2; ++ai)
 #pragma unroll
-            for (int m = 0; m < 4; ++m) { const int row = row0 + ai * 128 + m * 16; const float rs = row_rstd(ssq + (size_t)row * 16 + 8);
-#pragma unroll
-                for (int bj = 0; bj < 2; ++bj) *(u32x4*)(kv + (size_t)row * 2048 + col0 + bj * 128) = pack8(acc[ai][bj][m][0] * rs, acc[ai][bj][m][1] * rs); }
+            for (int m = 0; m < 4; ++m) { const int row = row0 + ai * 128 + m * 16; const float r = rs[ai * 4 + m];
+#pragma unroll
+                for (int bj = 0; bj < 2; ++bj) *(u32x4*)(kv + (size_t)row * 2048 + col0 + bj * 128) = pack8(acc[ai][bj][m][0] * r, acc[ai][bj][m][1] * r); }
     }
 };
 struct EpiGate {
     static constexpr bool PERM = true;
     unsigned* au; const bf16_t* xc; const float *ba, *bi, *sp;
-    __device__ __forceinline__ void operator()(const Acc& acc, const Unit& u, int wr, int wc, int fr, int fq) const {
+    __device__ __forceinline__ void operator()(Acc& acc, const Unit& u, int wr, int wc, int fr, int fq) const {
         const int row0 = u.pm * 256 + wr * 64 + fr, d = u.pn, ch0 = u.z * 128 + wc * 32 + 8 * fq;
         unsigned* aud = au + (size_t)d * M_ * 1024;
 #pragma unroll
         for (int n = 0; n < 2; ++n) {
             const int ch = ch0 + 4 * n;
             const f32x4 bav = *(const f32x4*)(ba + d * 1024 + ch), biv = *(const f32x4*)(bi + d * 1024 + ch), spv = *(const f32x4*)(sp + d * 1024 + ch) * (-8.0f * 1.4426950408889634f);
+            u32x2 xws[8];
+#pragma unroll
+            for (int k = 0; k < 8; ++k) xws[k] = *(const u32x2*)(xc + (size_t)(row0 + (k >> 2) * 128 + (k & 3) * 16) * 1024 + ch);
 #pragma unroll
             for (int ai = 0; ai < 2; ++ai)
 #pragma unroll
                 for (int m = 0; m < 4; ++m) { const int row = row0 + ai * 128 + m * 16;
-                    const u32x2 xw = *(const u32x2*)(xc + (size_t)row * 1024 + ch);
+                    const u32x2 xw = xws[ai * 4 + m];
                     const float xv[4] = {bf_lo(xw.x), bf_hi(xw.x), bf_lo(xw.y), bf_hi(xw.y)};
                     u32x4 o;
 #pragma unroll
@@ -290,27 +334,49 @@
         }
     }
 };
+#ifndef RES_PF
+#define RES_PF 1
+#endif
 struct EpiRes {
     static constexpr bool PERM = false;
-    float* out;
-    __device__ __forceinline__ void operator()(const Acc& acc, const Unit& u, int wr, int wc, int fr, int fq) const {
+    const float* src; float* out; bf16_t* hb; const fix_t* st_old; const float *g, *b; fix_t* st_new;
+    __device__ __forceinline__ void operator()(Acc& acc, const Unit& u, int wr, int wc, int fr, int fq) const {
         const int row0 = u.pm * 256 + wr * 64 + fr, col0 = u.pn * 256 + wc * 32 + 4 * fq;
-#pragma unroll
-        for (int ai = 0; ai < 2; ++ai)
-#pragma unroll
-            for (int m = 0; m < 4; ++m) { float* rowp = out + (size_t)(row0 + ai * 128 + m * 16) * 2048 + col0;
-#pragma unroll
-                for (int bj = 0; bj < 2; ++bj)
-#pragma unroll
-                    for (int n = 0; n < 2; ++n) { const f32x4 h = *(const f32x4*)(rowp + bj * 128 + n * 16); *(f32x4*)(rowp + bj * 128 + n * 16) = h * ALPHA + acc[ai][bj][m][n]; }
-                asm volatile("" ::: "memory"); }
+        f32x4 gv[4], bv[4], P[RES_PF + 1][4]; float mus[8], rss[8];
+#pragma unroll
+        for (int h = 0; h < 2; ++h) { fix_t r1[4], r2[4];
+#pragma unroll
+            for (int k = 0; k < 4; ++k) { const int row = row0 + h * 128 + k * 16; r1[k] = st_old[row]; r2[k] = st_old[M_ + row]; }
+#pragma unroll
+            for (int k = 0; k < 4; ++k) { mus[h * 4 + k] = from_fix(r1[k]) * (1.0f / 2048.0f); rss[h * 4 + k] = __builtin_amdgcn_rsqf(from_fix(r2[k]) * (1.0f / 2048.0f) - mus[h * 4 + k] * mus[h * 4 + k] + LN_EPS); } }
+#pragma unroll
+        for (int c = 0; c < 4; ++c) { gv[c] = *(const f32x4*)(g + col0 + (c >> 1) * 128 + (c & 1) * 16); bv[c] = *(const f32x4*)(b + col0 + (c >> 1) * 128 + (c & 1) * 16); }
+#define RES_LOAD(k) do { const size_t off_ = (size_t)(row0 + ((k) >> 2) * 128 + ((k) & 3) * 16) * 2048 + col0; _Pragma("unroll") for (int c = 0; c < 4; ++c) P[(k) % (RES_PF + 1)][c] = *(const f32x4*)(src + off_ + (c >> 1) * 128 + (c & 1) * 16); } while (0)
+#pragma unroll
+        for (int k = 0; k < RES_PF; ++k) RES_LOAD(k);
+#pragma unroll
+        for (int k = 0; k < 8; ++k) {
+            if (k + RES_PF < 8) RES_LOAD(k + RES_PF);
+            const int ai = k >> 2, m = k & 3; const size_t off = (size_t)(row0 + ai * 128 + m * 16) * 2048 + col0;
+            const float mu = mus[k], rs = rss[k];
+            float a1 = 0.f, a2 = 0.f;
+#pragma unroll
+            for (int c = 0; c < 4; ++c) { const int cc = (c >> 1) * 128 + (c & 1) * 16;
+                const f32x4 v = ((P[k % (RES_PF + 1)][c] - mu) * rs * gv[c] + bv[c]) * ALPHA + acc[ai][c >> 1][m][c & 1];
+                *(f32x4*)(out + off + cc) = v; u32x2 w; w.x = cvt_pk_bf16(v[0], v[1]); w.y = cvt_pk_bf16(v[2], v[3]); *(u32x2*)(hb + off + cc) = w;
+                a1 += (v[0] + v[1]) + (v[2] + v[3]); a2 += (v[0] * v[0] + v[1] * v[1]) + (v[2] * v[2] + v[3] * v[3]); }
+            a1 = sum_fq(a1); a2 = sum_fq(a2);
+            { const int row = row0 + ai * 128 + m * 16; if (fq == 0) fix_add(st_new + row, a1); else if (fq == 1) fix_add(st_new + M_ + row, a2); }
+        }
+#undef RES_LOAD
     }
 };
 struct EpiUp {
     static constexpr bool PERM = true;
-    bf16_t* f;
-    __device__ __forceinline__ void operator()(const Acc& acc, const Unit& u, int wr, int wc, int fr, int fq) const {
+    bf16_t* f; const fix_t* st; const float *cs, *bw;
+    __device__ __forceinline__ void operator()(Acc& acc, const Unit& u, int wr, int wc, int fr, int fq) const {
         const int row0 = u.pm * 256 + wr * 64 + fr, col0 = u.pn * 256 + wc * 32 + 8 * fq;
+        ln_correct<true>(acc, st, cs, bw, row0, col0);
 #pragma unroll
         for (int ai = 0; ai < 2; ++ai)
 #pragma unroll
@@ -482,24 +548,24 @@
 }
 }
 
-__device__ __forceinline__ void ln_rows(const float* src, float* dstf, bf16_t* dstb, const float* g, const float* b) {
+__device__ __forceinline__ void x_pass(const float* src, bf16_t* dstb, fix_t* st) {
     const int tid_ = otid(), lane = tid_ & 63, wave = tid_ >> 6;
     for (int row = blockIdx.x * 8 + wave; row < M_; row += gridDim.x * 8) {
-        const float* s = src + (size_t)row * 2048; f32x4 v[8]; float sum = 0.f;
-#pragma unroll
-        for (int i = 0; i < 8; ++i) { v[i] = *(const f32x4*)(s + i * 256 + lane * 4); sum += (v[i][0] + v[i][1]) + (v[i][2] + v[i][3]); }
-#pragma unroll
-        for (int o = 32; o >= 1; o >>= 1) sum += __shfl_xor(sum, o);
-        const float mu = sum * (1.0f / 2048.0f); float q = 0.f;
-#pragma unroll
-        for (int i = 0; i < 8; ++i) { v[i] = v[i] - mu; q += (v[i][0] * v[i][0] + v[i][1] * v[i][1]) + (v[i][2] * v[i][2] + v[i][3] * v[i][3]); }
-#pragma unroll
-        for (int o = 32; o >= 1; o >>= 1) q += __shfl_xor(q, o);
-        const float rstd = 1.0f / sqrtf(q * (1.0f / 2048.0f) + LN_EPS);
-#pragma unroll
-        for (int i = 0; i < 8; ++i) { const int c = i * 256 + lane * 4; const f32x4 gv = *(const f32x4*)(g + c), bv = *(const f32x4*)(b + c);
-            const f32x4 y = v[i] * rstd * gv + bv; *(f32x4*)(dstf + (size_t)row * 2048 + c) = y;
-            u32x2 w; w.x = cvt_pk_bf16(y[0], y[1]); w.y = cvt_pk_bf16(y[2], y[3]); *(u32x2*)(dstb + (size_t)row * 2048 + c) = w; }
+        const float* s = src + (size_t)row * 2048; f32x4 v[8]; float s1 = 0.f, s2 = 0.f;
+#pragma unroll
+        for (int i = 0; i < 8; ++i) { v[i] = *(const f32x4*)(s + i * 256 + lane * 4); s1 += (v[i][0] + v[i][1]) + (v[i][2] + v[i][3]); s2 += (v[i][0] * v[i][0] + v[i][1] * v[i][1]) + (v[i][2] * v[i][2] + v[i][3] * v[i][3]); }
+        s1 = wave_sum(s1, lane); s2 = wave_sum(s2, lane);
+        if (lane == 0) { st[row] = to_fix(s1); st[M_ + row] = to_fix(s2); }
+#pragma unroll
+        for (int i = 0; i < 8; ++i) { u32x2 w; w.x = cvt_pk_bf16(v[i][0], v[i][1]); w.y = cvt_pk_bf16(v[i][2], v[i][3]); *(u32x2*)(dstb + (size_t)row * 2048 + i * 256 + lane * 4) = w; }
+    }
+}
+__device__ __forceinline__ void ln_final(float* out, const fix_t* st, const float* g, const float* b) {
+    const int tid = otid();
+    for (size_t i = (size_t)blockIdx.x * 512 + tid; i < (size_t)M_ * 512; i += (size_t)gridDim.x * 512) {
+        const int row = (int)(i >> 9), c = (int)(i & 511) * 4; float mu, rs; row_ln(st, row, mu, rs);
+        const f32x4 P = *(const f32x4*)(out + i * 4), g4 = *(const f32x4*)(g + c), b4 = *(const f32x4*)(b + c);
+        *(f32x4*)(out + i * 4) = (P - mu) * rs * g4 + b4;
     }
 }
 __device__ __forceinline__ int colmap(int mode, int n) {
@@ -528,20 +594,45 @@
           *(u32x4*)(dst + i * 8) = w; } }
     __syncthreads();
 }
-__device__ __forceinline__ void convert_weights(const Params& p, int l, float* T) {
+constexpr int CT0 = 26 * 16, CT1 = CT0 + 12 * 4, CT2 = CT1 + 16 * 4, CT3 = CT2 + 32, CT4 = CT3 + 16 * 16, CT5 = CT4 + 64 * 16, CT6 = CT5 + 16 * 64;
+__device__ __forceinline__ void convert_weights(const Params& p, int l, int t0, int t1, float* T) {
     unsigned char* ws = p.ws;
-    constexpr int T0 = 26 * 16, T1 = T0 + 12 * 4, T2 = T1 + 16 * 4, T3 = T2 + 32, T4 = T3 + 16 * 16, T5 = T4 + 64 * 16, T6 = T5 + 16 * 64;
-    for (int t = blockIdx.x; t < T6; t += gridDim.x) {
-        if (t < T0) { const int nt = t % 26, kt = t / 26; cvt_tile(p.in[4] + (size_t)l * 2048 * NIN, NIN, (bf16_t*)(ws + W_IN), 2048, nt * 128, kt * 128, 0, nullptr, T); }
-        else if (t < T1) { const int u = t - T0, nt = u % 12, kt = u / 12; cvt_tile(p.in[7] + (size_t)l * 512 * 1536, 1536, (bf16_t*)(ws + W_UQ), 512, nt * 128, kt * 128, 1, p.in[5] + l * 512, T); }
-        else if (t < T2) { const int u = t - T1, nt = u % 16, kt = u / 16; cvt_tile(p.in[8] + (size_t)l * 512 * 2048, 2048, (bf16_t*)(ws + W_UKV), 512, nt * 128, kt * 128, 2, p.in[6] + l * 512, T); }
-        else if (t < T3) { const int mat = t - T2, gate = mat & 1, h = (mat >> 1) & 7, d = mat >> 4;
+    const float* ing = l == 0 ? p.in[2] : p.in[21] + (size_t)(l - 1) * 2048;
+    for (int t = t0 + blockIdx.x; t < t1; t += gridDim.x) {
+        if (t < CT0) { const int nt = t % 26, kt = t / 26; cvt_tile(p.in[4] + (size_t)l * 2048 * NIN, NIN, (bf16_t*)(ws + W_IN), 2048, nt * 128, kt * 128, 0, ing, T); }
+        else if (t < CT1) { const int u = t - CT0, nt = u % 12, kt = u / 12; cvt_tile(p.in[7] + (size_t)l * 512 * 1536, 1536, (bf16_t*)(ws + W_UQ), 512, nt * 128, kt * 128, 1, p.in[5] + l * 512, T); }
+        else if (t < CT2) { const int u = t - CT1, nt = u % 16, kt = u / 16; cvt_tile(p.in[8] + (size_t)l * 512 * 2048, 2048, (bf16_t*)(ws + W_UKV), 512, nt * 128, kt * 128, 2, p.in[6] + l * 512, T); }
+        else if (t < CT3) { const int mat = t - CT2, gate = mat & 1, h = (mat >> 1) & 7, d = mat >> 4;
             cvt_tile((gate ? p.in[13] : p.in[11]) + ((size_t)((l * 2 + d) * 8 + h)) * 128 * 128, 128, (bf16_t*)(ws + W_G) + (size_t)(h * 512 + d * 256 + gate * 128) * 128, 128, 0, 0, 2, nullptr, T); }
-        else if (t < T4) { const int u = t - T3, nt = u % 16, kt = u / 16; cvt_tile(p.in[16] + (size_t)l * 2048 * 2048, 2048, (bf16_t*)(ws + W_OUT), 2048, nt * 128, kt * 128, 2, nullptr, T); }
-        else if (t < T5) { const int u = t - T4, nt = u % 64, kt = u / 64; cvt_tile(p.in[19] + (size_t)l * 2048 * 8192, 8192, (bf16_t*)(ws + W_UP), 2048, nt * 128, kt * 128, 2, nullptr, T); }
-        else { const int u = t - T5, nt = u % 16, kt = u / 16; cvt_tile(p.in[20] + (size_t)l * 8192 * 2048, 2048, (bf16_t*)(ws + W_DN), 8192, nt * 128, kt * 128, 2, nullptr, T); }
-    }
-}
+        else if (t < CT4) { const int u = t - CT3, nt = u % 16, kt = u / 16; cvt_tile(p.in[16] + (size_t)l * 2048 * 2048, 2048, (bf16_t*)(ws + W_OUT), 2048, nt * 128, kt * 128, 2, nullptr, T); }
+        else if (t < CT5) { const int u = t - CT4, nt = u % 64, kt = u / 64; cvt_tile(p.in[19] + (size_t)l * 2048 * 8192, 8192, (bf16_t*)(ws + W_UP), 2048, nt * 128, kt * 128, 2, p.in[17] + (size_t)l * 2048, T); }
+        else { const int u = t - CT5, nt = u % 16, kt = u / 16; cvt_tile(p.in[20] + (size_t)l * 8192 * 2048, 2048, (bf16_t*)(ws + W_DN), 8192, nt * 128, kt * 128, 2, nullptr, T); }
+    }
+}
+__device__ __forceinline__ void colsum_pass(const bf16_t* Bt, int N, const float* lg, const float* lb, float* cs, float* bw) {
+    const int tid = otid(), lane = tid & 63, wave = tid >> 6;
+    float ratio[32];
+#pragma unroll
+    for (int i = 0; i < 4; ++i)
+#pragma unroll
+        for (int j = 0; j < 8; ++j) { const int k = i * 512 + lane * 8 + j; ratio[i * 8 + j] = lb[k] * __builtin_amdgcn_rcpf(lg[k]); }
+    for (int n = blockIdx.x * 8 + wave; n < N; n += gridDim.x * 8) {
+        u32x4 w[4];
+#pragma unroll
+        for (int i = 0; i < 4; ++i) w[i] = *(const u32x4*)(Bt + (size_t)n * 2048 + i * 512 + lane * 8);
+        float c = 0.f, bb = 0.f;
+#pragma unroll
+        for (int i = 0; i < 4; ++i) { const float v[8] = {bf_lo(w[i].x), bf_hi(w[i].x), bf_lo(w[i].y), bf_hi(w[i].y), bf_lo(w[i].z), bf_hi(w[i].z), bf_lo(w[i].w), bf_hi(w[i].w)};
+#pragma unroll
+            for (int j = 0; j < 8; ++j) { c += v[j]; bb += v[j] * ratio[i * 8 + j]; } }
+        c = wave_sum(c, lane); bb = wave_sum(bb, lane);
+        if (lane == 0) { cs[n] = c; bw[n] = bb; }
+    }
+}
+__device__ __forceinline__ void colsum_in(const Params& p, int l) { float* csb = (float*)(p.ws + WS_CSB) + (size_t)l * CSB_L;
+    colsum_pass((const bf16_t*)(p.ws + W_IN), NINP, l == 0 ? p.in[2] : p.in[21] + (size_t)(l - 1) * 2048, l == 0 ? p.in[3] : p.in[22] + (size_t)(l - 1) * 2048, csb + CSB_IN, csb + CSB_IN + NINP); }
+__device__ __forceinline__ void colsum_up(const Params& p, int l) { float* csb = (float*)(p.ws + WS_CSB) + (size_t)l * CSB_L;
+    colsum_pass((const bf16_t*)(p.ws + W_UP), DFF, p.in[17] + (size_t)l * 2048, p.in[18] + (size_t)l * 2048, csb + CSB_UP, csb + CSB_UP + DFF); }
 __device__ __forceinline__ void make_tables(const Params& p) {
     const int* pos = (const int*)p.in[1]; float* cosT = (float*)(p.ws + WS_COS); float* sinT = (float*)(p.ws + WS_SIN); float* sp = (float*)(p.ws + WS_SP);
     const int tid = otid();
@@ -620,20 +711,29 @@
     bf16_t* hb = (bf16_t*)(ws + WS_HB);
     const float* cosT = (const float*)(ws + WS_COS); const float* sinT = (const float*)(ws + WS_SIN);
 
-    for (int rep = 0; rep <= REP_THIN; ++rep) {
+    fix_t* stats0 = (fix_t*)(ws + WS_ST);
+#define stats stats0
+    { const int tid = otid();
+      for (size_t i = (size_t)blockIdx.x * 512 + tid; i < (size_t)8 * 2 * M_; i += (size_t)gridDim.x * 512) stats[(size_t)2 * M_ + i] = 0ull;
+    }
     make_tables(p);
-    ln_rows(p.in[0], p.out, hb, p.in[2], p.in[3]);
-    convert_weights(p, 0, (float*)lds);
-    }
+    x_pass(p.in[0], hb, stats);
+    grid.sync();
+    convert_weights(p, 0, 0, CT6, (float*)lds);
+    grid.sync();
+    colsum_in(p, 0); colsum_up(p, 0);
     grid.sync();
 
 #pragma unroll 1
     for (int l = 0; l < DEPTH; ++l) {
+        const float* csb = (const float*)(ws + WS_CSB) + (size_t)l * CSB_L;
+        fix_t* st0 = (fix_t*)(ws + WS_ST) + (size_t)(2 * l) * 2 * M_; fix_t* st1 = st0 + 2 * M_; fix_t* st2 = st1 + 2 * M_;
+        if (l > 0) { colsum_up(p, l); convert_weights(p, l, CT5, CT6, (float*)lds); }
         { pg8::Order S = pg8::make_order(hb, 2048, ws + W_IN, 2048, M_, NINP, 2048);
-          EpiIn E{(bf16_t*)(ws + WS_CQ), (bf16_t*)(ws + WS_CKV), (bf16_t*)(ws + WS_XL), (bf16_t*)(ws + WS_GG), (bf16_t*)(ws + WS_KPE), (float*)(ws + WS_SSQ), cosT, sinT};
+          EpiIn E{(bf16_t*)(ws + WS_CQ), (bf16_t*)(ws + WS_CKV), (bf16_t*)(ws + WS_XL), (bf16_t*)(ws + WS_GG), (bf16_t*)(ws + WS_KPE), (float*)(ws + WS_SSQ), cosT, sinT, st0, csb + CSB_IN, csb + CSB_IN + NINP};
           pg8::gemm_phase(ldsl, S, E); }
         grid.sync();
-        for (int rep = 0; rep <= REP_THIN; ++rep) conv_phase(p, l);
+        conv_phase(p, l);
         { pg8::Order S = pg8::make_order(ws + WS_CQ, 512, ws + W_UQ, 512, M_, 1536, 512);
           EpiQ E{(bf16_t*)(ws + WS_Q), (const float*)(ws + WS_SSQ), cosT, sinT};
           pg8::gemm_phase(ldsl, S, E); }
@@ -644,7 +744,6 @@
         {
             const bf16_t* Q = (const bf16_t*)(ws + WS_Q); const bf16_t* KV = (const bf16_t*)(ws + WS_KV); const bf16_t* KPE = (const bf16_t*)(ws + WS_KPE); bf16_t* ycat = (bf16_t*)(ws + WS_YCAT);
             const int G = gridDim.x, bx = blockIdx.x;
-            for (int rep = 0; rep <= REP_ATT; ++rep)
             for (int L = bx; L < 1024; L += G) {
                 int pair, qb;
                 if (G == 256) { const int i = L >> 8, c = L & 255, xcd = c & 7, j = c >> 3; pair = i * 16 + xcd * 2 + (j >> 4); qb = j & 15; } else { pair = L >> 4; qb = L & 15; }
@@ -659,26 +758,27 @@
           EpiGate E{(unsigned*)(ws + WS_AU), (const bf16_t*)(ws + WS_XC), p.in[12] + (size_t)l * 2048, p.in[14] + (size_t)l * 2048, (const float*)(ws + WS_SP) + (size_t)l * 2048};
           pg8::gemm_phase(ldsl, S, E); }
         grid.sync();
-        for (int rep = 0; rep <= REP_THIN; ++rep) scan_local(p);
+        scan_local(p);
+        if (l + 1 < DEPTH) { __syncthreads(); convert_weights(p, l + 1, 0, CT3, (float*)lds); }
         grid.sync();
-        for (int rep = 0; rep <= REP_THIN; ++rep) scan_apply(p);
+        if (l + 1 < DEPTH) colsum_in(p, l + 1);
+        scan_apply(p);
         grid.sync();
         { pg8::Order S = pg8::make_order(ws + WS_YCAT, 2048, ws + W_OUT, 2048, M_, 2048, 2048);
-          EpiRes E{p.out}; pg8::gemm_phase(ldsl, S, E); }
+          EpiRes E{l == 0 ? p.in[0] : p.out, p.out, hb, st0, l == 0 ? p.in[2] : p.in[21] + (size_t)(l - 1) * 2048, l == 0 ? p.in[3] : p.in[22] + (size_t)(l - 1) * 2048, st1};
+          pg8::gemm_phase(ldsl, S, E); }
         grid.sync();
-        if (REP_THIN) ln_rows(p.out, (float*)(ws + WS_F), (bf16_t*)(ws + WS_F + 256 * MiB), p.in[17] + (size_t)l * 2048, p.in[18] + (size_t)l * 2048);
-        ln_rows(p.out, p.out, hb, p.in[17] + (size_t)l * 2048, p.in[18] + (size_t)l * 2048);
+        if (l + 1 < DEPTH) { convert_weights(p, l + 1, CT3, CT4, (float*)lds); }
+        { pg8::Order S = pg8::make_order(hb, 2048, ws + W_UP, 2048, M_, DFF, 2048);
+          EpiUp E{(bf16_t*)(ws + WS_F), st1, csb + CSB_UP, csb + CSB_UP + DFF}; pg8::gemm_phase(ldsl, S, E); }
         grid.sync();
-        { pg8::Order S = pg8::make_order(hb, 2048, ws + W_UP, 2048, M_, DFF, 2048);
-          EpiUp E{(bf16_t*)(ws + WS_F)}; pg8::gemm_phase(ldsl, S, E); }
+        if (l + 1 < DEPTH) { convert_weights(p, l + 1, CT4, CT5, (float*)lds); }
+        { pg8::Order S = pg8::make_order(ws + WS_F, 8192, ws + W_DN, 8192, M_, 2048, 8192);
+          EpiRes E{p.out, p.out, hb, st1, p.in[17] + (size_t)l * 2048, p.in[18] + (size_t)l * 2048, st2};
+          pg8::gemm_phase(ldsl, S, E); }
         grid.sync();
-        { pg8::Order S = pg8::make_order(ws + WS_F, 8192, ws + W_DN, 8192, M_, 2048, 8192);
-          EpiRes E{p.out}; pg8::gemm_phase(ldsl, S, E); }
-        grid.sync();
-        if (REP_THIN) ln_rows(p.out, (float*)(ws + WS_F), (bf16_t*)(ws + WS_F + 256 * MiB), p.in[21] + (size_t)l * 2048, p.in[22] + (size_t)l * 2048);
-        ln_rows(p.out, p.out, hb, p.in[21] + (size_t)l * 2048, p.in[22] + (size_t)l * 2048);
-        if (l + 1 < DEPTH) { __syncthreads(); for (int rep = 0; rep <= REP_THIN; ++rep) convert_weights(p, l + 1, (float*)lds); grid.sync(); }
-    }
+    }
+    ln_final(p.out, (const fix_t*)(p.ws + WS_ST) + (size_t)(2 * DEPTH) * 2 * M_, p.in[21] + (size_t)(DEPTH - 1) * 2048, p.in[22] + (size_t)(DEPTH - 1) * 2048);
 }
 
 extern "C" void kernel_launch(void* const* d_in, const int* in_sizes, int n_in, void* d_out, int out_size, void* d_ws, size_t ws_size, hipStream_t stream) {
```

Result: faster. 17.45 ms (-3.7%).
